# Optimization experiments

Measured on AMD Instinct MI355X. Metric: run time of the kernel, lower is better.

The kernel has to match this reference:

```python
"""Hybrid decoder block with parallel head groups (Hymba-style integration).

Each layer: sandwich-normalised single mixer sub-layer whose mixing width is split
into two head groups fed by ONE combined input projection:
  group A: chunked causal gMLP spatial gating (8 heads x 128 ch, chunks of 128 positions)
  group B: Griffin RG-LRU (width-4 causal depthwise conv + real-gated linear recurrence,
           8 block-diagonal gate blocks of 128 ch)
Each branch is multiplied by its own SiLU gate path (Mamba-block widening), RMS-normalised
per branch (Hymba branch norm / scale), concatenated and sent through ONE output projection.
After the post-norm residual add, a Gemma-3n style per-layer input embedding p[l] is
projected to D_MODEL, gated by sigmoid(W h), and added to the residual.

Inputs:  x (BATCH, SEQ, D_MODEL), p (DEPTH, BATCH, SEQ, 256), per-layer weights stacked on DEPTH.
Output:  (BATCH, SEQ, D_MODEL).
"""
import jax, jax.numpy as jnp
from jax import lax

D_MODEL = 2048
BATCH = 4
SEQ = 8192
DEPTH = 1

D_MIX = D_MODEL
D_GMLP = D_MIX // 2
D_LRU = D_MIX - D_GMLP
CHUNK = 128
GMLP_HEAD_DIM = 128
N_GMLP_HEADS = D_GMLP // GMLP_HEAD_DIM
LRU_BLOCK = 128
N_LRU_BLOCKS = D_LRU // LRU_BLOCK
CONV_WIDTH = 4
LRU_C = 8.0
D_PLE = 256
EPS = 1e-6
D_IN_PROJ = 3 * D_GMLP + 2 * D_LRU


def rmsnorm(x, g):
    xf = x.astype(jnp.float32)
    y = xf * lax.rsqrt(jnp.mean(xf * xf, axis=-1, keepdims=True) + EPS)
    return (y * g.astype(jnp.float32)).astype(x.dtype)


def layernorm(x, g, b):
    xf = x.astype(jnp.float32)
    mu = jnp.mean(xf, axis=-1, keepdims=True)
    xc = xf - mu
    y = xc * lax.rsqrt(jnp.mean(xc * xc, axis=-1, keepdims=True) + EPS)
    return (y * g.astype(jnp.float32) + b.astype(jnp.float32)).astype(x.dtype)


def gmlp_branch(u, v, ln_g, ln_b, w_s, b_s):
    bsz, s, _ = v.shape
    u = jax.nn.gelu(u)
    v = layernorm(jax.nn.gelu(v), ln_g, ln_b)
    vc = v.reshape(bsz, s // CHUNK, CHUNK, N_GMLP_HEADS, GMLP_HEAD_DIM)
    causal = jnp.tril(jnp.ones((CHUNK, CHUNK), dtype=bool))
    w = jnp.where(causal[None], w_s, jnp.zeros_like(w_s))
    mixed = jnp.einsum('hts,bcshd->bcthd', w, vc) + jnp.transpose(b_s)[None, None, :, :, None]
    return u * mixed.reshape(bsz, s, D_GMLP)


def _lin_rec_combine(left, right):
    a_l, b_l = left
    a_r, b_r = right
    return a_l * a_r, a_r * b_l + b_r


def rglru_branch(xb, conv_w, conv_b, w_a, b_a, w_x, b_x, lam):
    bsz, s, c = xb.shape
    xc = lax.conv_general_dilated(
        xb, conv_w, window_strides=(1,), padding=[(CONV_WIDTH - 1, 0)],
        dimension_numbers=('NWC', 'WIO', 'NWC'), feature_group_count=c) + conv_b
    xh = xc.reshape(bsz, s, N_LRU_BLOCKS, LRU_BLOCK)
    r = jax.nn.sigmoid(jnp.einsum('bshi,hij->bshj', xh, w_a) + b_a).reshape(bsz, s, c)
    i = jax.nn.sigmoid(jnp.einsum('bshi,hij->bshj', xh, w_x) + b_x).reshape(bsz, s, c)
    log_a = -LRU_C * r.astype(jnp.float32) * jax.nn.softplus(-lam.astype(jnp.float32))
    a = jnp.exp(log_a)
    mult = jnp.sqrt(-jnp.expm1(2.0 * log_a))
    is_first = (jnp.arange(s) == 0)[None, :, None]
    mult = jnp.where(is_first, jnp.ones_like(mult), mult)
    bt = mult * (i * xc).astype(jnp.float32)
    _, h = lax.associative_scan(_lin_rec_combine, (a, bt), axis=1)
    return h.astype(xb.dtype)


def setup_inputs(seed: int = 0) -> dict:
    key = jax.random.key(seed)
    ks = jax.random.split(key, 24)
    f32 = jnp.float32
    n = lambda k, shape, scale: jax.random.normal(k, shape, f32) * scale
    gain = lambda k, shape: 1.0 + 0.01 * jax.random.normal(k, shape, f32)
    x = jax.random.normal(ks[0], (BATCH, SEQ, D_MODEL), f32)
    p = jax.random.normal(ks[1], (DEPTH, BATCH, SEQ, D_PLE), f32)
    pre_g = gain(ks[2], (DEPTH, D_MODEL))
    w_in = n(ks[3], (DEPTH, D_MODEL, D_IN_PROJ), D_MODEL ** -0.5)
    gmlp_ln_g = gain(ks[4], (DEPTH, D_GMLP))
    gmlp_ln_b = n(ks[5], (DEPTH, D_GMLP), 0.01)
    gmlp_ws = n(ks[6], (DEPTH, N_GMLP_HEADS, CHUNK, CHUNK), CHUNK ** -0.5)
    gmlp_bs = gain(ks[7], (DEPTH, N_GMLP_HEADS, CHUNK))
    conv_w = n(ks[8], (DEPTH, CONV_WIDTH, 1, D_LRU), CONV_WIDTH ** -0.5)
    conv_b = n(ks[9], (DEPTH, D_LRU), 0.01)
    w_a = n(ks[10], (DEPTH, N_LRU_BLOCKS, LRU_BLOCK, LRU_BLOCK), LRU_BLOCK ** -0.5)
    b_a = n(ks[11], (DEPTH, N_LRU_BLOCKS, LRU_BLOCK), 0.01)
    w_x = n(ks[12], (DEPTH, N_LRU_BLOCKS, LRU_BLOCK, LRU_BLOCK), LRU_BLOCK ** -0.5)
    b_x = n(ks[13], (DEPTH, N_LRU_BLOCKS, LRU_BLOCK), 0.01)
    a0 = jax.random.uniform(ks[14], (DEPTH, D_LRU), f32, 0.9, 0.999)
    s0 = a0 ** (1.0 / LRU_C)
    lam = jnp.log(s0) - jnp.log1p(-s0)
    gmlp_out_g = gain(ks[15], (DEPTH, D_GMLP))
    lru_out_g = gain(ks[16], (DEPTH, D_LRU))
    w_out = n(ks[17], (DEPTH, D_MIX, D_MODEL), D_MIX ** -0.5)
    post_g = gain(ks[18], (DEPTH, D_MODEL))
    w_pe = n(ks[19], (DEPTH, D_PLE, D_MODEL), D_PLE ** -0.5)
    w_pg = n(ks[20], (DEPTH, D_MODEL, D_MODEL), D_MODEL ** -0.5)
    return {"x": x, "p": p, "pre_g": pre_g, "w_in": w_in, "gmlp_ln_g": gmlp_ln_g,
            "gmlp_ln_b": gmlp_ln_b, "gmlp_ws": gmlp_ws, "gmlp_bs": gmlp_bs,
            "conv_w": conv_w, "conv_b": conv_b, "w_a": w_a, "b_a": b_a, "w_x": w_x,
            "b_x": b_x, "lam": lam, "gmlp_out_g": gmlp_out_g, "lru_out_g": lru_out_g,
            "w_out": w_out, "post_g": post_g, "w_pe": w_pe, "w_pg": w_pg}


def reference(x, p, pre_g, w_in, gmlp_ln_g, gmlp_ln_b, gmlp_ws, gmlp_bs, conv_w, conv_b,
              w_a, b_a, w_x, b_x, lam, gmlp_out_g, lru_out_g, w_out, post_g, w_pe, w_pg):
    h = x
    splits = [D_GMLP, 2 * D_GMLP, 3 * D_GMLP, 3 * D_GMLP + D_LRU]
    for l in range(DEPTH):
        hn = rmsnorm(h, pre_g[l])
        z = hn @ w_in[l]
        u, v, gate_a, xb, gate_b = jnp.split(z, splits, axis=-1)
        ya = gmlp_branch(u, v, gmlp_ln_g[l], gmlp_ln_b[l], gmlp_ws[l], gmlp_bs[l]) * jax.nn.silu(gate_a)
        yb = rglru_branch(xb, conv_w[l], conv_b[l], w_a[l], b_a[l], w_x[l], b_x[l], lam[l]) * jax.nn.silu(gate_b)
        y = jnp.concatenate([rmsnorm(ya, gmlp_out_g[l]), rmsnorm(yb, lru_out_g[l])], axis=-1)
        h = h + rmsnorm(y @ w_out[l], post_g[l])
        h = h + (p[l] @ w_pe[l]) * jax.nn.sigmoid(h @ w_pg[l])
    return h
```

## Files before the change

### kernel.hip

```cpp
#define MK_N_LAUNCHES 1
#define PROBE_DOUBLE 0
#include <hip/hip_runtime.h>
#include <hip/hip_cooperative_groups.h>
#include <cstdio>
#include <cstdint>
namespace cg = cooperative_groups;
namespace pg8 {
#define PG8_LAS __attribute__((address_space(3)))
typedef unsigned short bf16_t;
typedef short bf16x8 __attribute__((ext_vector_type(8)));
typedef float f32x4 __attribute__((ext_vector_type(4)));
typedef unsigned u32x4 __attribute__((ext_vector_type(4)));
constexpr int BM = 256, BK = 64, HALF = 128, HTB = HALF * BK * 2  , STAGE_BYTES = 8 * HTB, NXCD = 8, WGM = 8;

__host__ __device__ __forceinline__ int lds_byte(int r, int c) { const int st = (r >> 4) * 2 + (c >> 5), rr = r & 15, cc = c & 31, ob = rr * 64 + cc * 2; return st * 1024 + (ob ^ (((ob >> 9) & 1) << 5)); }
__host__ __device__ __forceinline__ void stage_rc(int b, int& R, int& C) { const int st = b / 1024, sb = b % 1024, swz = sb ^ (((sb >> 9) & 1) << 5); R = (st >> 1) * 16 + swz / 64; C = (st & 1) * 32 + (swz % 64) / 2; }
__host__ __device__ __forceinline__ int perm32(int rho) { const int n = rho >> 4, i = rho & 15; return 8 * (i >> 2) + 4 * n + (i & 3); }

struct Unit { int pm, pn; };
struct Gemm { const bf16_t* A; const bf16_t* Bt; int M, N, K; };

struct StaticOrder {
    int nM, nN, nwg, G, c;
    __host__ __device__ void init(int M, int N, int G_, int c_) { nM = M / BM; nN = N / BM; nwg = nM * nN; G = G_; c = c_; }
    __host__ __device__ bool next(int i, Unit& u) const {
        const long L = (long)i * G + c; if (L >= nwg) return false;
        int wgid = (int)L; { const int q = nwg / NXCD, r = nwg % NXCD, xcd = wgid % NXCD, off = wgid / NXCD; wgid = (xcd < r ? xcd * (q + 1) : r * (q + 1) + (xcd - r) * q) + off; }
        const int nig = WGM * nN, gid = wgid / nig, fm = gid * WGM, gsz = (nM - fm) < WGM ? (nM - fm) : WGM;
        u.pm = fm + ((wgid % nig) % gsz); u.pn = (wgid % nig) / gsz; return true;
    }
    __device__ __forceinline__ void a_ready(const Unit&) const {}
    __device__ __forceinline__ void done(const Unit&) const {}
};

__device__ __forceinline__ unsigned cvt_pk_bf16(float lo, float hi) { unsigned r; asm volatile("v_cvt_pk_bf16_f32 %0, %1, %2" : "=v"(r) : "v"(lo), "v"(hi)); return r; }
typedef float f32x2 __attribute__((ext_vector_type(2)));
typedef unsigned u32x2 __attribute__((ext_vector_type(2)));
__device__ __forceinline__ float fast_sigmoid(float x) { return __builtin_amdgcn_rcpf(1.0f + __expf(-x)); }

struct EpiPlain {
    static constexpr bool PERM = true, AFTER_DRAIN = false, MIDSCALE = false;
    bf16_t* O; int ldc;
    __device__ __forceinline__ void operator()(const f32x4 (&acc)[2][2][4][2], const Unit& u, int wr, int wc, int fr, int fq) const {
        const int row0 = u.pm * BM + wr * 64 + fr, col0 = u.pn * BM + wc * 32 + 8 * fq;
#pragma unroll
        for (int ai = 0; ai < 2; ++ai)
#pragma unroll
            for (int m = 0; m < 4; ++m) { bf16_t* rowp = O + (size_t)(row0 + ai * HALF + m * 16) * ldc + col0;
#pragma unroll
                for (int bj = 0; bj < 2; ++bj) { const f32x4 v0 = acc[ai][bj][m][0], v1 = acc[ai][bj][m][1];
                    u32x4 w; w.x = cvt_pk_bf16(v0[0], v0[1]); w.y = cvt_pk_bf16(v0[2], v0[3]); w.z = cvt_pk_bf16(v1[0], v1[1]); w.w = cvt_pk_bf16(v1[2], v1[3]);
                    *(u32x4*)(rowp + bj * HALF) = w; } }
    }
};

struct EpiZ {
    static constexpr bool PERM = true, AFTER_DRAIN = false, MIDSCALE = false;
    bf16_t* Z; int ldc; f32x2* vst;
    __device__ __forceinline__ void operator()(const f32x4 (&acc)[2][2][4][2], const Unit& u, int wr, int wc, int fr, int fq) const {
        const int row0 = u.pm * BM + wr * 64 + fr, col0 = u.pn * BM + wc * 32 + 8 * fq;
        const int grp = u.pn >> 2;
#pragma unroll
        for (int ai = 0; ai < 2; ++ai)
#pragma unroll
            for (int m = 0; m < 4; ++m) { const int row = row0 + ai * HALF + m * 16; bf16_t* rowp = Z + (size_t)row * ldc + col0;
                float s = 0.f, q = 0.f;
#pragma unroll
                for (int bj = 0; bj < 2; ++bj) { f32x4 v[2] = {acc[ai][bj][m][0], acc[ai][bj][m][1]};
                    if (grp != 3) {
#pragma unroll
                        for (int n = 0; n < 2; ++n)
#pragma unroll
                            for (int j = 0; j < 4; ++j) { const float x = v[n][j]; const float a = (grp < 2) ? 1.5957691216f * (x + 0.044715f * x * x * x) : x; v[n][j] = x * fast_sigmoid(a); }
                    }
                    if (grp == 1) {
#pragma unroll
                        for (int n = 0; n < 2; ++n)
#pragma unroll
                            for (int j = 0; j < 4; ++j) { s += v[n][j]; q += v[n][j] * v[n][j]; }
                    }
                    u32x4 w; w.x = cvt_pk_bf16(v[0][0], v[0][1]); w.y = cvt_pk_bf16(v[0][2], v[0][3]); w.z = cvt_pk_bf16(v[1][0], v[1][1]); w.w = cvt_pk_bf16(v[1][2], v[1][3]);
                    *(u32x4*)(rowp + bj * HALF) = w; }
                if (grp == 1) { s += __shfl_xor(s, 16); s += __shfl_xor(s, 32); q += __shfl_xor(q, 16); q += __shfl_xor(q, 32);
                    if (fq == 0) vst[(size_t)row * 16 + (u.pn - 4) * 4 + wc] = (f32x2){s, q}; }
            }
    }
};

struct EpiO {
    static constexpr bool PERM = true, AFTER_DRAIN = false, MIDSCALE = true;
    bf16_t* O; int ldc; float* sso; const PG8_LAS f32x2* rr; mutable int ui;
    __device__ __forceinline__ void midscale(f32x4 (&acc)[2][2][4][2], int wr, int fr) const {
#pragma unroll
        for (int ai = 0; ai < 2; ++ai)
#pragma unroll
            for (int m = 0; m < 4; ++m) { const float s = rr[ui * 256 + ai * HALF + wr * 64 + m * 16 + fr].x;
#pragma unroll
                for (int bj = 0; bj < 2; ++bj)
#pragma unroll
                    for (int n = 0; n < 2; ++n) acc[ai][bj][m][n] *= s; }
    }
    __device__ __forceinline__ void operator()(const f32x4 (&acc)[2][2][4][2], const Unit& u, int wr, int wc, int fr, int fq) const {
        const int row0 = u.pm * BM + wr * 64 + fr, col0 = u.pn * BM + wc * 32 + 8 * fq;
#pragma unroll
        for (int ai = 0; ai < 2; ++ai)
#pragma unroll
            for (int m = 0; m < 4; ++m) { const int row = row0 + ai * HALF + m * 16; bf16_t* rowp = O + (size_t)row * ldc + col0;
                const float s = rr[ui * 256 + ai * HALF + wr * 64 + m * 16 + fr].y;
                float q = 0.f;
#pragma unroll
                for (int bj = 0; bj < 2; ++bj) { const f32x4 v0 = acc[ai][bj][m][0] * s, v1 = acc[ai][bj][m][1] * s;
#pragma unroll
                    for (int j = 0; j < 4; ++j) { q += v0[j] * v0[j]; q += v1[j] * v1[j]; }
                    u32x4 w; w.x = cvt_pk_bf16(v0[0], v0[1]); w.y = cvt_pk_bf16(v0[2], v0[3]); w.z = cvt_pk_bf16(v1[0], v1[1]); w.w = cvt_pk_bf16(v1[2], v1[3]);
                    *(u32x4*)(rowp + bj * HALF) = w; }
                q += __shfl_xor(q, 16); q += __shfl_xor(q, 32);
                if (fq == 0) sso[(size_t)row * 32 + u.pn * 4 + wc] = q;
            }
        ++ui;
    }
};

struct EpiOut {
    static constexpr bool PERM = false, AFTER_DRAIN = false, MIDSCALE = false;
    float* out; const float* x; const bf16_t* o; const bf16_t* pe; const float* rstd; const float* pg; int ldc;
    __device__ __forceinline__ void operator()(const f32x4 (&acc)[2][2][4][2], const Unit& u, int wr, int wc, int fr, int fq) const {
        const int row0 = u.pm * BM + wr * 64 + fr, col0 = u.pn * BM + wc * 32 + 4 * fq;
#pragma unroll
        for (int ai = 0; ai < 2; ++ai)
#pragma unroll
            for (int m = 0; m < 4; ++m) { const int row = row0 + ai * HALF + m * 16; const size_t off = (size_t)row * ldc + col0; const float rs = rstd[row];
#pragma unroll
                for (int bj = 0; bj < 2; ++bj)
#pragma unroll
                    for (int n = 0; n < 2; ++n) { const size_t o2 = off + bj * HALF + n * 16;
                        const f32x4 xv = *(const f32x4*)(x + o2); const u32x2 ow = *(const u32x2*)(o + o2); const u32x2 pw = *(const u32x2*)(pe + o2);
                        const f32x4 gv = *(const f32x4*)(pg + col0 + bj * HALF + n * 16); const f32x4 a = acc[ai][bj][m][n];
                        f32x4 r;
                        r[0] = xv[0] + __uint_as_float(ow.x << 16) * rs * gv[0] + __uint_as_float(pw.x << 16) * fast_sigmoid(a[0]);
                        r[1] = xv[1] + __uint_as_float(ow.x & 0xffff0000u) * rs * gv[1] + __uint_as_float(pw.x & 0xffff0000u) * fast_sigmoid(a[1]);
                        r[2] = xv[2] + __uint_as_float(ow.y << 16) * rs * gv[2] + __uint_as_float(pw.y << 16) * fast_sigmoid(a[2]);
                        r[3] = xv[3] + __uint_as_float(ow.y & 0xffff0000u) * rs * gv[3] + __uint_as_float(pw.y & 0xffff0000u) * fast_sigmoid(a[3]);
                        *(f32x4*)(out + o2) = r; }
                asm volatile("" ::: "memory"); }
    }
};

template <class Epi, class Sched, bool ALIGN_EPI = false, bool SP2 = false>
__device__ __forceinline__ void gemm_phase(PG8_LAS unsigned char* lds, const Gemm g, const Sched& S, const Epi& E, int tid_in) {
    int tid_ = tid_in; asm volatile("" : "+v"(tid_));
    const int tid = tid_, wid = __builtin_amdgcn_readfirstlane(tid >> 6), lane = tid & 63, wr = wid >> 2, wc = wid & 3, fr = lane & 15, fq = lane >> 4;
    const int K = g.K, nt = K / BK;
    unsigned voffA[2], voffB[2];
#pragma unroll
    for (int i = 0; i < 2; ++i) { int R, C; stage_rc(tid * 16 + i * 8192, R, C); const int Rb = Epi::PERM ? ((R & ~31) + perm32(R & 31)) : R;
        voffA[i] = (unsigned)(R * K + C) * 2u; voffB[i] = (unsigned)(Rb * K + C) * 2u; }
    const size_t kstep = (size_t)(BK * 2);
    const size_t hstep = (size_t)HALF * K * 2;
    const size_t tstep = 2 * hstep;
    const unsigned ldsw = (unsigned)wid * 1024u;
    const int aoff = lds_byte(wr * 64 + fr, fq * 8), boff = lds_byte(wc * 32 + fr, fq * 8);
#define PG8_SA(b, h) (((b) * 2 + (h)) * HTB)
#define PG8_SB(b, h) ((4 + (b) * 2 + (h)) * HTB)
#define PG8_STAGE(bufoff, gbase, voff) do { _Pragma("unroll") for (int _i = 0; _i < 2; ++_i) \
        __builtin_amdgcn_global_load_lds((const unsigned*)((const char*)(gbase) + (voff)[_i]), (PG8_LAS unsigned*)(lds + (bufoff) + ldsw + _i * 8192), 16, 0, 0); } while (0)
#define PG8_LDA(dst, b, h) do { _Pragma("unroll") for (int m = 0; m < 4; ++m) _Pragma("unroll") for (int k = 0; k < 2; ++k) dst[m][k] = *(const PG8_LAS bf16x8*)(lds + PG8_SA(b, h) + aoff + m * 2048 + k * 1024); } while (0)
#define PG8_LDB(dst, b, h) do { _Pragma("unroll") for (int n = 0; n < 2; ++n) _Pragma("unroll") for (int k = 0; k < 2; ++k) dst[n][k] = *(const PG8_LAS bf16x8*)(lds + PG8_SB(b, h) + boff + n * 2048 + k * 1024); } while (0)
#define PG8_MMA(ai, bj, At, Bt) do { __builtin_amdgcn_s_setprio(1); _Pragma("unroll") for (int m = 0; m < 4; ++m) _Pragma("unroll") for (int n = 0; n < 2; ++n) _Pragma("unroll") for (int k = 0; k < 2; ++k) \
        acc[ai][bj][m][n] = __builtin_amdgcn_mfma_f32_16x16x32_bf16(Bt[n][k], At[m][k], acc[ai][bj][m][n], 0, 0, 0); __builtin_amdgcn_s_setprio(0); } while (0)
#define PG8_WAIT_V(n) asm volatile("s_waitcnt vmcnt(" #n ")" ::: "memory")
#define PG8_WAIT_L(n) asm volatile("s_waitcnt lgkmcnt(" #n ")" ::: "memory")
#define PG8_BAR __builtin_amdgcn_s_barrier()
#define PG8_SCHED __builtin_amdgcn_sched_barrier(0)
    Unit cur, nxt; int ui = 0;
    if (!S.next(0, cur)) return;
    f32x4 acc[2][2][4][2];
#pragma unroll
    for (int a = 0; a < 2; ++a)
#pragma unroll
        for (int b = 0; b < 2; ++b)
#pragma unroll
            for (int m = 0; m < 4; ++m)
#pragma unroll
                for (int n = 0; n < 2; ++n) acc[a][b][m][n] = (f32x4){0.f, 0.f, 0.f, 0.f};
    bf16x8 At[4][2], B0[2][2], B1[2][2];
    const char* cA = (const char*)g.A + (size_t)cur.pm * tstep; const char* cB = (const char*)g.Bt + (size_t)cur.pn * tstep;
    S.a_ready(cur);
    if constexpr (SP2) {
        PG8_STAGE(PG8_SB(0, 0), cB, voffB); PG8_STAGE(PG8_SB(0, 1), cB + hstep, voffB); PG8_STAGE(PG8_SA(0, 0), cA, voffA); PG8_STAGE(PG8_SA(0, 1), cA + hstep, voffA);
        if (wr == 1) PG8_BAR;
        PG8_WAIT_V(2); PG8_BAR;
        PG8_STAGE(PG8_SB(1, 0), cB + kstep, voffB); PG8_STAGE(PG8_SA(1, 0), cA + kstep, voffA); PG8_STAGE(PG8_SB(1, 1), cB + hstep + kstep, voffB);
        PG8_WAIT_V(6); PG8_BAR;
    } else {
        PG8_STAGE(PG8_SB(0, 0), cB, voffB); PG8_STAGE(PG8_SA(0, 0), cA, voffA); PG8_STAGE(PG8_SB(0, 1), cB + hstep, voffB); PG8_STAGE(PG8_SA(0, 1), cA + hstep, voffA);
        if (wr == 1) PG8_BAR;
        PG8_WAIT_V(4); PG8_BAR;
        PG8_STAGE(PG8_SB(1, 0), cB + kstep, voffB); PG8_STAGE(PG8_SA(1, 0), cA + kstep, voffA); PG8_STAGE(PG8_SB(1, 1), cB + hstep + kstep, voffB);
        PG8_WAIT_V(6); PG8_BAR;
    }
    for (;;) {
        const bool has_next = S.next(ui + 1, nxt);
        const char* nA = has_next ? (const char*)g.A + (size_t)nxt.pm * tstep : cA; const char* nB = has_next ? (const char*)g.Bt + (size_t)nxt.pn * tstep : cB;
        for (int t = 0; t < nt; t += 2) {
            const bool last = (t == nt - 2);
            const char* a1 = cA + (size_t)(t + 1) * kstep;
            const char* a2 = last ? nA : cA + (size_t)(t + 2) * kstep; const char* b2 = last ? nB : cB + (size_t)(t + 2) * kstep;
            const char* a3 = a2 + kstep; const char* b3 = b2 + kstep;
            if (last && has_next) S.a_ready(nxt);
            if constexpr (Epi::MIDSCALE) { if (t == nt / 2) E.midscale(acc, wr, fr); }
            if constexpr (SP2) {
            PG8_LDB(B0, 0, 0); PG8_LDB(B1, 0, 1); PG8_SCHED; PG8_LDA(At, 0, 0); PG8_STAGE(PG8_SA(1, 1), a1 + hstep, voffA);
            PG8_WAIT_V(8); PG8_WAIT_L(0); PG8_BAR; PG8_MMA(0, 0, At, B0); PG8_MMA(0, 1, At, B1); PG8_BAR; PG8_SCHED;
            PG8_LDA(At, 0, 1); PG8_STAGE(PG8_SB(0, 0), b2, voffB); PG8_STAGE(PG8_SB(0, 1), b2 + hstep, voffB); PG8_STAGE(PG8_SA(0, 0), a2, voffA);
            PG8_WAIT_V(8); PG8_WAIT_L(0); PG8_BAR; PG8_MMA(1, 0, At, B0); PG8_MMA(1, 1, At, B1); PG8_BAR; PG8_SCHED;
            PG8_LDB(B0, 1, 0); PG8_LDB(B1, 1, 1); PG8_SCHED; PG8_LDA(At, 1, 0); PG8_STAGE(PG8_SA(0, 1), a2 + hstep, voffA);
            PG8_WAIT_V(8); PG8_WAIT_L(0); PG8_BAR; PG8_MMA(0, 0, At, B0); PG8_MMA(0, 1, At, B1); PG8_BAR; PG8_SCHED;
            PG8_LDA(At, 1, 1); PG8_STAGE(PG8_SB(1, 0), b3, voffB); PG8_STAGE(PG8_SB(1, 1), b3 + hstep, voffB); PG8_STAGE(PG8_SA(1, 0), a3, voffA);
            PG8_WAIT_V(8); PG8_WAIT_L(0); PG8_BAR; PG8_MMA(1, 0, At, B0); PG8_MMA(1, 1, At, B1); PG8_BAR; PG8_SCHED;
            } else {
            PG8_LDB(B0, 0, 0); PG8_SCHED; PG8_LDA(At, 0, 0); PG8_STAGE(PG8_SA(1, 1), a1 + hstep, voffA);
            PG8_WAIT_L(8); PG8_BAR; PG8_WAIT_L(0); PG8_MMA(0, 0, At, B0); PG8_BAR; PG8_SCHED;
            PG8_LDB(B1, 0, 1); PG8_STAGE(PG8_SB(0, 0), b2, voffB);
            PG8_BAR; PG8_WAIT_L(0); PG8_MMA(0, 1, At, B1); PG8_BAR;
            PG8_LDA(At, 0, 1); PG8_STAGE(PG8_SA(0, 0), a2, voffA);
            PG8_BAR; PG8_WAIT_L(0); PG8_MMA(1, 0, At, B0); PG8_BAR; PG8_SCHED;
            PG8_STAGE(PG8_SB(0, 1), b2 + hstep, voffB);
            PG8_WAIT_V(6); PG8_BAR; PG8_MMA(1, 1, At, B1); PG8_BAR;
            PG8_LDB(B0, 1, 0); PG8_SCHED; PG8_LDA(At, 1, 0); PG8_STAGE(PG8_SA(0, 1), a2 + hstep, voffA);
            PG8_WAIT_L(8); PG8_BAR; PG8_WAIT_L(0); PG8_MMA(0, 0, At, B0); PG8_BAR; PG8_SCHED;
            PG8_LDB(B1, 1, 1); PG8_STAGE(PG8_SB(1, 0), b3, voffB);
            PG8_BAR; PG8_WAIT_L(0); PG8_MMA(0, 1, At, B1); PG8_BAR;
            PG8_LDA(At, 1, 1); PG8_STAGE(PG8_SA(1, 0), a3, voffA);
            PG8_BAR; PG8_WAIT_L(0); PG8_MMA(1, 0, At, B0); PG8_BAR; PG8_SCHED;
            PG8_STAGE(PG8_SB(1, 1), b3 + hstep, voffB);
            PG8_WAIT_V(6); PG8_BAR; PG8_MMA(1, 1, At, B1); PG8_BAR;
            }
        }
        if constexpr (ALIGN_EPI) { if (wr == 0) PG8_BAR; }
        if constexpr (!Epi::AFTER_DRAIN) { E(acc, cur, wr, wc, fr, fq); S.done(cur); }
        if (!has_next) break;
#pragma unroll
        for (int a = 0; a < 2; ++a)
#pragma unroll
            for (int b = 0; b < 2; ++b)
#pragma unroll
                for (int m = 0; m < 4; ++m)
#pragma unroll
                    for (int n = 0; n < 2; ++n) acc[a][b][m][n] = (f32x4){0.f, 0.f, 0.f, 0.f};
        cur = nxt; cA = nA; cB = nB; ++ui;
        if constexpr (ALIGN_EPI) { if (wr == 1) PG8_BAR; }
    }
    PG8_WAIT_V(0);
    if constexpr (!ALIGN_EPI) { if (wr == 0) PG8_BAR; }
    PG8_BAR;
    if constexpr (Epi::AFTER_DRAIN) { E.fused(acc, cur, wr, wc, fr, fq, lds, wid, lane); S.done(cur); }
#undef PG8_SA
#undef PG8_SB
#undef PG8_STAGE
#undef PG8_LDA
#undef PG8_LDB
#undef PG8_MMA
#undef PG8_WAIT_V
#undef PG8_WAIT_L
#undef PG8_BAR
#undef PG8_SCHED
}
}

constexpr int BATCH = 4, SEQ = 8192, DM = 2048, M = BATCH * SEQ, DG = 1024, DL = 1024, NZ = 5120, DP = 256, CHK = 128, NH = 8;
constexpr float EPS = 1e-6f;
constexpr int NWAVES = 8, NTHR = NWAVES * 64;
#ifndef MK_N_LAUNCHES
#define MK_N_LAUNCHES 1
#endif
constexpr int N_PHASES = 8;
#ifndef PROBE_DOUBLE
#define PROBE_DOUBLE 0
#endif
#define REPS(k) for (int rep_ = 0; rep_ < 1 + ((PROBE_DOUBLE >> (k)) & 1); ++rep_)

constexpr size_t MiB = 1u << 20;
constexpr size_t WS_WIN = 2 * MiB;
constexpr size_t WS_WOUT = 22 * MiB;
constexpr size_t WS_WPG = 30 * MiB;
constexpr size_t WS_WPE = 38 * MiB;
constexpr size_t WS_WA = 39 * MiB;
constexpr size_t WS_WX = WS_WA + 256 * 1024;
constexpr size_t WS_WSM = WS_WX + 256 * 1024;
constexpr size_t WS_VST = 40 * MiB;
constexpr size_t WS_SSA = 44 * MiB;
constexpr size_t WS_SSB = 45 * MiB;
constexpr size_t WS_SSO = 46 * MiB;
constexpr size_t WS_AGG = 50 * MiB;
constexpr size_t WS_RSTD = 52 * MiB;
constexpr size_t WS_A1 = 64 * MiB;
constexpr size_t WS_PBF = 192 * MiB;
constexpr size_t WS_PE = 208 * MiB;
constexpr size_t WS_Z = 336 * MiB;
constexpr size_t WS_Y = 656 * MiB;
constexpr size_t WS_O = 784 * MiB;
constexpr size_t WS_END = 912 * MiB;

constexpr int LDS_BYTES = 147456;
constexpr int IMG0 = 0, IMG1 = 32768, IMG2 = 65536, IMG3 = 98304, MISC = 131072;
constexpr int MISC_STAT = MISC, MISC_PART = MISC + 1024, MISC_CPART = MISC + 5120;

#define LAS __attribute__((address_space(3)))
typedef unsigned short bf16;
typedef unsigned char uchar;
typedef float f32x4 __attribute__((ext_vector_type(4)));
typedef float f32x2 __attribute__((ext_vector_type(2)));
typedef unsigned u32x4 __attribute__((ext_vector_type(4)));
typedef unsigned u32x2 __attribute__((ext_vector_type(2)));
typedef short bf16x8 __attribute__((ext_vector_type(8)));

__device__ __forceinline__ unsigned f2bf(float f) { unsigned u = __builtin_bit_cast(unsigned, f); return (u + 0x7fffu + ((u >> 16) & 1u)) >> 16; }
__device__ __forceinline__ unsigned pk2(float lo, float hi) { unsigned r; asm("v_cvt_pk_bf16_f32 %0, %1, %2" : "=v"(r) : "v"(lo), "v"(hi)); return r; }
__device__ __forceinline__ float bflo(unsigned w) { return __uint_as_float(w << 16); }
__device__ __forceinline__ float bfhi(unsigned w) { return __uint_as_float(w & 0xffff0000u); }
__device__ __forceinline__ float wave_sum(float v) {
#pragma unroll
    for (int o = 1; o < 64; o <<= 1) v += __shfl_xor(v, o);
    return v;
}
__device__ __forceinline__ float sigmoidf_(float x) { return __builtin_amdgcn_rcpf(1.0f + __expf(-x)); }

struct Args { const float* in[21]; float* out; unsigned char* ws; int ph_lo, ph_hi; };
typedef const __attribute__((address_space(4))) Args* ArgP;
struct Frame {
    LAS uchar* lds;
    int tid, lane, wave, G, bid;
    int wv;
    ArgP ap;
};
#define PHASE_BEGIN(F) do { int w_ = (F).wv; unsigned z_ = 0u; ArgP a_ = (ArgP)__builtin_amdgcn_kernarg_segment_ptr(); asm volatile("" : "+s"(w_), "+s"(a_), "+s"(z_)); \
    const int l_ = (int)__builtin_amdgcn_mbcnt_hi(~0u, __builtin_amdgcn_mbcnt_lo(~0u, z_));     \
    (F).lane = l_; (F).wave = w_; (F).tid = w_ * 64 + l_; (F).ap = a_; } while (0)

__device__ __forceinline__ void p0_transpose_item(const float* W, int K, int N, bf16* WT, LAS float* scr, int item, int lane, const float* ks0, const float* ks1, int ksplit) {
    const int nblk = N / 32, kb = item / nblk, nb = item % nblk, k0 = 64 * kb, n0 = 32 * nb;
#pragma unroll 8
    for (int i = 0; i < 32; ++i) { const int kk = 2 * i + (lane >> 5); float v = W[(size_t)(k0 + kk) * N + n0 + (lane & 31)];
        if (ks0) { const int k = k0 + kk; v *= (k < ksplit) ? ks0[k] : ks1[k - ksplit]; }
        scr[kk * 33 + (lane & 31)] = v; }
    asm volatile("s_waitcnt lgkmcnt(0)" ::: "memory");
    const int c = lane & 7;
#pragma unroll
    for (int j = 0; j < 4; ++j) { const int n = (lane >> 3) + 8 * j; const LAS float* s = scr + (8 * c) * 33 + n;
        u32x4 o; o.x = pk2(s[0 * 33], s[1 * 33]); o.y = pk2(s[2 * 33], s[3 * 33]); o.z = pk2(s[4 * 33], s[5 * 33]); o.w = pk2(s[6 * 33], s[7 * 33]);
        *(u32x4*)(WT + (size_t)(n0 + n) * K + k0 + 8 * c) = o; }
    asm volatile("s_waitcnt lgkmcnt(0)" ::: "memory");
}

__device__ __forceinline__ void p0_prologue(Frame& F) {
    LAS float* scr = (LAS float*)(F.lds + F.wave * 16384);
    const int gw = F.bid * NWAVES + F.wave, NGW = F.G * NWAVES;
    const float* w_in = F.ap->in[3]; const float* w_out = F.ap->in[17]; const float* w_pe = F.ap->in[19]; const float* w_pg = F.ap->in[20];
    const float* w_a = F.ap->in[10]; const float* w_x = F.ap->in[12];
    bf16* WIN = (bf16*)(((uchar*)F.ap->ws) + WS_WIN); bf16* WOUT = (bf16*)(((uchar*)F.ap->ws) + WS_WOUT); bf16* WPG = (bf16*)(((uchar*)F.ap->ws) + WS_WPG); bf16* WPE = (bf16*)(((uchar*)F.ap->ws) + WS_WPE);
    bf16* WA = (bf16*)(((uchar*)F.ap->ws) + WS_WA); bf16* WX = (bf16*)(((uchar*)F.ap->ws) + WS_WX); bf16* WSM = (bf16*)(((uchar*)F.ap->ws) + WS_WSM);
    constexpr int I_IN = (DM / 64) * (NZ / 32), I_OUT = (DM / 64) * (DM / 32), I_PG = I_OUT, I_PE = (DP / 64) * (DM / 32), I_SM = 16 * 8;
    constexpr int NITEMS = I_IN + I_OUT + I_PG + I_PE + I_SM;
    for (int it = gw; it < NITEMS; it += NGW) {
        int r = it;
        if (r < I_IN) { p0_transpose_item(w_in, DM, NZ, WIN, scr, r, F.lane, nullptr, nullptr, 0); continue; } r -= I_IN;
        if (r < I_OUT) { p0_transpose_item(w_out, DM, DM, WOUT, scr, r, F.lane, F.ap->in[15], F.ap->in[16], DG); continue; } r -= I_OUT;
        if (r < I_PG) { p0_transpose_item(w_pg, DM, DM, WPG, scr, r, F.lane, nullptr, nullptr, 0); continue; } r -= I_PG;
        if (r < I_PE) { p0_transpose_item(w_pe, DP, DM, WPE, scr, r, F.lane, nullptr, nullptr, 0); continue; } r -= I_PE;
        { const int mat = r >> 3, sub = r & 7;
          const float* src = (mat < 8 ? w_a : w_x) + (size_t)(mat & 7) * 16384; bf16* dst = (mat < 8 ? WA : WX) + (size_t)(mat & 7) * 16384;
          p0_transpose_item(src, 128, 128, dst, scr, sub, F.lane, nullptr, nullptr, 0); }
    }
    { const float* ws_ = F.ap->in[6]; const int gt = F.bid * NTHR + F.tid, NGT = F.G * NTHR;
      for (int i = gt; i < NH * CHK * CHK / 2; i += NGT) { const int e = 2 * i, s = e & 127, t = (e >> 7) & 127; const f32x2 v = *(const f32x2*)(ws_ + e);
          ((unsigned*)WSM)[i] = pk2(s <= t ? v.x : 0.f, (s + 1) <= t ? v.y : 0.f); } }
    { const float* x = F.ap->in[0]; const float* pg = F.ap->in[2]; bf16* A1 = (bf16*)(((uchar*)F.ap->ws) + WS_A1);
      for (int m = gw; m < M; m += NGW) {
          const f32x4* xr = (const f32x4*)(x + (size_t)m * DM) + F.lane; f32x4 v[8]; float ss = 0.f;
#pragma unroll
          for (int j = 0; j < 8; ++j) { v[j] = xr[64 * j]; ss += (v[j].x * v[j].x + v[j].y * v[j].y) + (v[j].z * v[j].z + v[j].w * v[j].w); }
          const float rstd = 1.0f / sqrtf(wave_sum(ss) * (1.0f / DM) + EPS);
          u32x2* o8 = (u32x2*)(A1 + (size_t)m * DM) + F.lane;
#pragma unroll
          for (int j = 0; j < 8; ++j) { const f32x4 g = ((const f32x4*)pg)[F.lane + 64 * j];
              u32x2 o; o.x = pk2(v[j].x * rstd * g.x, v[j].y * rstd * g.y); o.y = pk2(v[j].z * rstd * g.z, v[j].w * rstd * g.w); o8[64 * j] = o; }
      } }
    { const float* p = F.ap->in[1]; bf16* PB = (bf16*)(((uchar*)F.ap->ws) + WS_PBF); const size_t gt = (size_t)F.bid * NTHR + F.tid, NGT = (size_t)F.G * NTHR;
      for (size_t i = gt; i < (size_t)M * DP / 8; i += NGT) { const f32x4 a = ((const f32x4*)p)[2 * i], b = ((const f32x4*)p)[2 * i + 1];
          u32x4 o; o.x = pk2(a.x, a.y); o.y = pk2(a.z, a.w); o.z = pk2(b.x, b.y); o.w = pk2(b.z, b.w); ((u32x4*)PB)[i] = o; } }
}

__device__ __forceinline__ int sw16(int row) { return (row ^ (row >> 3)) & 15; }
__device__ __forceinline__ int img_off(int row, int chunk) { return row * 256 + ((chunk ^ sw16(row)) << 4); }
__device__ __forceinline__ void load_img(LAS uchar* img, const bf16* src, int tid) {
#pragma unroll
    for (int i = 0; i < 4; ++i) { const int q = tid + NTHR * i, row = q >> 4, ch = q & 15; const u32x4 v = *(const u32x4*)(src + row * 128 + ch * 8); *(LAS u32x4*)(img + img_off(row, ch)) = v; }
}
#define DPP_F(oldv, srcv, ctrl) __builtin_bit_cast(float, __builtin_amdgcn_update_dpp(__builtin_bit_cast(int, (float)(oldv)), __builtin_bit_cast(int, (float)(srcv)), (ctrl), 0xf, 0xf, false))

__device__ __forceinline__ void gmlp_unit(Frame& F, int c, int h) {
    const int tid = F.tid, lane = F.lane, w = F.wave, fr = lane & 15, fq = lane >> 4;
    const int t0 = c * CHK, tg4 = tid >> 4, cg = tid & 15;
    const bf16* Z = (const bf16*)(((uchar*)F.ap->ws) + WS_Z); bf16* Y = (bf16*)(((uchar*)F.ap->ws) + WS_Y);
    const f32x2* vst = (const f32x2*)(((uchar*)F.ap->ws) + WS_VST); float* SSA = (float*)(((uchar*)F.ap->ws) + WS_SSA);
    LAS f32x2* stat = (LAS f32x2*)(F.lds + MISC_STAT); LAS float* part = (LAS float*)(F.lds + MISC_PART);
    u32x4 gv[4], uu[4], gg[4];
#pragma unroll
    for (int j = 0; j < 4; ++j) { const bf16* zr = Z + (size_t)(t0 + 4 * tg4 + j) * NZ + 128 * h + 8 * cg;
        uu[j] = *(const u32x4*)zr; gv[j] = *(const u32x4*)(zr + DG); gg[j] = *(const u32x4*)(zr + 2 * DG); }
    if (tid < 128) { const f32x2* vp = vst + (size_t)(t0 + tid) * 16; float s = 0.f, q = 0.f;
#pragma unroll
        for (int k = 0; k < 16; ++k) { const f32x2 v = vp[k]; s += v.x; q += v.y; }
        const float mean = s * (1.0f / DG); float var = q * (1.0f / DG) - mean * mean; var = var > 0.f ? var : 0.f;
        stat[tid] = (f32x2){mean, 1.0f / sqrtf(var + EPS)}; }
    __syncthreads();
    {
        const float* lg = F.ap->in[4] + 128 * h + 8 * cg; const float* lb = F.ap->in[5] + 128 * h + 8 * cg;
        const f32x4 g0 = *(const f32x4*)lg, g1 = *(const f32x4*)(lg + 4), b0 = *(const f32x4*)lb, b1 = *(const f32x4*)(lb + 4);
        const float gsc[8] = {g0.x, g0.y, g0.z, g0.w, g1.x, g1.y, g1.z, g1.w}, bsc[8] = {b0.x, b0.y, b0.z, b0.w, b1.x, b1.y, b1.z, b1.w};
        float nv[4][8];
#pragma unroll
        for (int j = 0; j < 4; ++j) { const f32x2 st = stat[4 * tg4 + j]; const unsigned wv[4] = {gv[j].x, gv[j].y, gv[j].z, gv[j].w};
#pragma unroll
            for (int k = 0; k < 4; ++k) { nv[j][2 * k] = (bflo(wv[k]) - st.x) * st.y * gsc[2 * k] + bsc[2 * k]; nv[j][2 * k + 1] = (bfhi(wv[k]) - st.x) * st.y * gsc[2 * k + 1] + bsc[2 * k + 1]; } }
#pragma unroll
        for (int cc = 0; cc < 8; ++cc) { const int d = 8 * cg + cc; u32x2 o; o.x = pk2(nv[0][cc], nv[1][cc]); o.y = pk2(nv[2][cc], nv[3][cc]);
            *(LAS u32x2*)(F.lds + IMG0 + d * 256 + (((tg4 >> 1) ^ sw16(d)) << 4) + (tg4 & 1) * 8) = o; }
#pragma unroll
        for (int j = 0; j < 4; ++j) { *(LAS u32x4*)(F.lds + IMG2 + img_off(4 * tg4 + j, cg)) = uu[j]; *(LAS u32x4*)(F.lds + IMG3 + img_off(4 * tg4 + j, cg)) = gg[j]; }
    }
    __syncthreads();
    f32x4 acc[8];
#pragma unroll
    for (int T = 0; T < 8; ++T) acc[T] = (f32x4){0.f, 0.f, 0.f, 0.f};
    bf16x8 af[4];
#pragma unroll
    for (int kk = 0; kk < 4; ++kk) af[kk] = *(const LAS bf16x8*)(F.lds + IMG0 + img_off(16 * w + fr, 4 * kk + fq));
#pragma unroll
    for (int T = 0; T < 8; ++T)
#pragma unroll
        for (int kk = 0; kk <= (T >> 1); ++kk) { const bf16x8 bfr = *(const LAS bf16x8*)(F.lds + IMG1 + img_off(16 * T + fr, 4 * kk + fq));
            acc[T] = __builtin_amdgcn_mfma_f32_16x16x32_bf16(af[kk], bfr, acc[T], 0, 0, 0); }
    const float* bs = F.ap->in[7] + h * CHK;
#pragma unroll
    for (int T = 0; T < 8; ++T) { const int t = 16 * T + fr; const float bsv = bs[t];
        const int o = img_off(t, 2 * w + (fq >> 1)) + (fq & 1) * 8;
        const u32x2 uw = *(const LAS u32x2*)(F.lds + IMG2 + o), gw = *(const LAS u32x2*)(F.lds + IMG3 + o);
        const float y0 = bflo(uw.x) * (acc[T][0] + bsv) * bflo(gw.x), y1 = bfhi(uw.x) * (acc[T][1] + bsv) * bfhi(gw.x);
        const float y2 = bflo(uw.y) * (acc[T][2] + bsv) * bflo(gw.y), y3 = bfhi(uw.y) * (acc[T][3] + bsv) * bfhi(gw.y);
        float q = (y0 * y0 + y1 * y1) + (y2 * y2 + y3 * y3);
        u32x2 ow; ow.x = pk2(y0, y1); ow.y = pk2(y2, y3);
        *(u32x2*)(Y + (size_t)(t0 + t) * DM + 128 * h + 16 * w + 4 * fq) = ow;
        q += __shfl_xor(q, 16); q += __shfl_xor(q, 32);
        if (fq == 0) part[w * 128 + t] = q; }
    __syncthreads();
    if (tid < 128) { float s = 0.f;
#pragma unroll
        for (int k = 0; k < 8; ++k) s += part[k * 128 + tid];
        SSA[(size_t)(t0 + tid) * 8 + h] = s; }
}

template <bool APPLY>
__device__ __forceinline__ void lru_unit(Frame& F, int c, int h) {
    const int tid = F.tid, lane = F.lane, w = F.wave, fr = lane & 15, fq = lane >> 4;
    const int t0 = c * CHK, tseq0 = t0 & (SEQ - 1), tg4 = tid >> 4, cg = tid & 15;
    const bf16* Z = (const bf16*)(((uchar*)F.ap->ws) + WS_Z); bf16* Y = (bf16*)(((uchar*)F.ap->ws) + WS_Y);
    f32x2* AGG = (f32x2*)(((uchar*)F.ap->ws) + WS_AGG); float* SSB = (float*)(((uchar*)F.ap->ws) + WS_SSB);
    LAS float* part = (LAS float*)(F.lds + MISC_PART); LAS f32x2* cpart = (LAS f32x2*)(F.lds + MISC_CPART);
    u32x4 xb[7], gg[4];
#pragma unroll
    for (int k = 0; k < 7; ++k) { const int trel = 4 * tg4 - 3 + k;
        if (tseq0 + trel >= 0) xb[k] = *(const u32x4*)(Z + (size_t)(t0 + trel) * NZ + 3 * DG + 128 * h + 8 * cg); else xb[k] = (u32x4){0u, 0u, 0u, 0u}; }
    if (APPLY) {
#pragma unroll
        for (int j = 0; j < 4; ++j) gg[j] = *(const u32x4*)(Z + (size_t)(t0 + 4 * tg4 + j) * NZ + 4 * DG + 128 * h + 8 * cg);
        const int ch = tid & 127, pt = tid >> 7, cs = c & 63, cb0 = c - cs; const int lo = 16 * pt, hi = (16 * pt + 16 < cs) ? 16 * pt + 16 : cs;
        float A = 1.f, B = 0.f;
        for (int cc = lo; cc < hi; ++cc) { const f32x2 ab = AGG[(size_t)(cb0 + cc) * DL + 128 * h + ch]; B = ab.x * B + ab.y; A = ab.x * A; }
        cpart[pt * 128 + ch] = (f32x2){A, B};
    }
    {
        const float* cw = F.ap->in[8] + 128 * h + 8 * cg; const float* cbp = F.ap->in[9] + 128 * h + 8 * cg;
        float wk[4][8], cbv[8];
#pragma unroll
        for (int k = 0; k < 4; ++k) { const f32x4 a = *(const f32x4*)(cw + k * DL), b = *(const f32x4*)(cw + k * DL + 4);
            wk[k][0] = a.x; wk[k][1] = a.y; wk[k][2] = a.z; wk[k][3] = a.w; wk[k][4] = b.x; wk[k][5] = b.y; wk[k][6] = b.z; wk[k][7] = b.w; }
        { const f32x4 a = *(const f32x4*)cbp, b = *(const f32x4*)(cbp + 4); cbv[0] = a.x; cbv[1] = a.y; cbv[2] = a.z; cbv[3] = a.w; cbv[4] = b.x; cbv[5] = b.y; cbv[6] = b.z; cbv[7] = b.w; }
        float xc[4][8];
#pragma unroll
        for (int j = 0; j < 4; ++j)
#pragma unroll
            for (int e = 0; e < 8; ++e) xc[j][e] = cbv[e];
#pragma unroll
        for (int k = 0; k < 7; ++k) { const unsigned wv[4] = {xb[k].x, xb[k].y, xb[k].z, xb[k].w};
#pragma unroll
            for (int e2 = 0; e2 < 4; ++e2) { const float lo_ = bflo(wv[e2]), hi_ = bfhi(wv[e2]);
#pragma unroll
                for (int j = 0; j < 4; ++j) { const int kw = k - j; if (kw >= 0 && kw < 4) { xc[j][2 * e2] += wk[kw][2 * e2] * lo_; xc[j][2 * e2 + 1] += wk[kw][2 * e2 + 1] * hi_; } } } }
#pragma unroll
        for (int j = 0; j < 4; ++j) { u32x4 o; o.x = pk2(xc[j][0], xc[j][1]); o.y = pk2(xc[j][2], xc[j][3]); o.z = pk2(xc[j][4], xc[j][5]); o.w = pk2(xc[j][6], xc[j][7]);
            *(LAS u32x4*)(F.lds + IMG0 + img_off(4 * tg4 + j, cg)) = o;
            if (APPLY) *(LAS u32x4*)(F.lds + IMG3 + img_off(4 * tg4 + j, cg)) = gg[j]; }
    }
    __syncthreads();
    f32x4 accA[8], accX[8];
#pragma unroll
    for (int T = 0; T < 8; ++T) { accA[T] = (f32x4){0.f, 0.f, 0.f, 0.f}; accX[T] = (f32x4){0.f, 0.f, 0.f, 0.f}; }
    {
        bf16x8 afa[4], afx[4];
#pragma unroll
        for (int kk = 0; kk < 4; ++kk) { afa[kk] = *(const LAS bf16x8*)(F.lds + IMG1 + img_off(16 * w + fr, 4 * kk + fq)); afx[kk] = *(const LAS bf16x8*)(F.lds + IMG2 + img_off(16 * w + fr, 4 * kk + fq)); }
#pragma unroll
        for (int T = 0; T < 8; ++T)
#pragma unroll
            for (int kk = 0; kk < 4; ++kk) { const bf16x8 bfr = *(const LAS bf16x8*)(F.lds + IMG0 + img_off(16 * T + fr, 4 * kk + fq));
                accA[T] = __builtin_amdgcn_mfma_f32_16x16x32_bf16(afa[kk], bfr, accA[T], 0, 0, 0);
                accX[T] = __builtin_amdgcn_mfma_f32_16x16x32_bf16(afx[kk], bfr, accX[T], 0, 0, 0); }
    }
    const int chl = 16 * w + 4 * fq;
    float ba[4], bx[4], sp[4], H[4], Ap[4];
    { const f32x4 a = *(const f32x4*)(F.ap->in[11] + 128 * h + chl), b = *(const f32x4*)(F.ap->in[13] + 128 * h + chl), lm = *(const f32x4*)(F.ap->in[14] + 128 * h + chl);
      ba[0] = a.x; ba[1] = a.y; ba[2] = a.z; ba[3] = a.w; bx[0] = b.x; bx[1] = b.y; bx[2] = b.z; bx[3] = b.w;
      const float lmv[4] = {lm.x, lm.y, lm.z, lm.w};
#pragma unroll
      for (int r = 0; r < 4; ++r) { const float xx = -lmv[r]; const float spl = (xx > 0.f ? xx : 0.f) + log1pf(__expf(-fabsf(xx)));
          sp[r] = -8.0f * 1.44269504f * spl; ba[r] *= -1.44269504f; bx[r] *= -1.44269504f; } }
#pragma unroll
    for (int r = 0; r < 4; ++r) { H[r] = 0.f; Ap[r] = 1.f; }
    if (APPLY) {
#pragma unroll
        for (int r = 0; r < 4; ++r) { float hh = 0.f;
#pragma unroll
            for (int p = 0; p < 4; ++p) { const f32x2 ab = cpart[p * 128 + chl + r]; hh = ab.x * hh + ab.y; }
            H[r] = hh; } }
#pragma unroll
    for (int T = 0; T < 8; ++T) { const int t = 16 * T + fr; const bool first = (tseq0 + t) == 0;
        const int o = img_off(t, 2 * w + (fq >> 1)) + (fq & 1) * 8;
        const u32x2 xw = *(const LAS u32x2*)(F.lds + IMG0 + o);
        const float xcv[4] = {bflo(xw.x), bfhi(xw.x), bflo(xw.y), bfhi(xw.y)};
        float gvv[4] = {0.f, 0.f, 0.f, 0.f};
        if (APPLY) { const u32x2 gw = *(const LAS u32x2*)(F.lds + IMG3 + o); gvv[0] = bflo(gw.x); gvv[1] = bfhi(gw.x); gvv[2] = bflo(gw.y); gvv[3] = bfhi(gw.y); }
        float yv[4];
#pragma unroll
        for (int r = 0; r < 4; ++r) {
            const float rg = __builtin_amdgcn_rcpf(1.0f + __builtin_amdgcn_exp2f(__builtin_fmaf(accA[T][r], -1.44269504f, ba[r])));
            const float ig = __builtin_amdgcn_rcpf(1.0f + __builtin_amdgcn_exp2f(__builtin_fmaf(accX[T][r], -1.44269504f, bx[r])));
            const float a = __builtin_amdgcn_exp2f(sp[r] * rg);
            const float m2 = __builtin_fmaf(-a, a, 1.0f);
            const float mult = first ? 1.0f : __builtin_amdgcn_sqrtf(m2);
            float A = a, B = mult * (ig * xcv[r]);
            { float Aq, Bq;
              Aq = DPP_F(1.0f, A, 0x111); Bq = DPP_F(0.0f, B, 0x111); B = A * Bq + B; A = A * Aq;
              Aq = DPP_F(1.0f, A, 0x112); Bq = DPP_F(0.0f, B, 0x112); B = A * Bq + B; A = A * Aq;
              Aq = DPP_F(1.0f, A, 0x114); Bq = DPP_F(0.0f, B, 0x114); B = A * Bq + B; A = A * Aq;
              Aq = DPP_F(1.0f, A, 0x118); Bq = DPP_F(0.0f, B, 0x118); B = A * Bq + B; A = A * Aq; }
            const float At = DPP_F(0.0f, A, 0x15F), Bt = DPP_F(0.0f, B, 0x15F);
            const float hv = A * H[r] + B;
            H[r] = At * H[r] + Bt; Ap[r] = Ap[r] * At;
            yv[r] = hv * gvv[r];
        }
        if (APPLY) {
            float q = (yv[0] * yv[0] + yv[1] * yv[1]) + (yv[2] * yv[2] + yv[3] * yv[3]);
            u32x2 ow; ow.x = pk2(yv[0], yv[1]); ow.y = pk2(yv[2], yv[3]);
            *(u32x2*)(Y + (size_t)(t0 + t) * DM + DG + 128 * h + chl) = ow;
            q += __shfl_xor(q, 16); q += __shfl_xor(q, 32);
            if (fq == 0) part[w * 128 + t] = q;
        }
    }
    if (!APPLY) { if (fr == 0) {
#pragma unroll
        for (int r = 0; r < 4; ++r) AGG[(size_t)c * DL + 128 * h + chl + r] = (f32x2){Ap[r], H[r]}; } }
    __syncthreads();
    if (APPLY) { if (tid < 128) { float s = 0.f;
#pragma unroll
        for (int k = 0; k < 8; ++k) s += part[k * 128 + tid];
        SSB[(size_t)(t0 + tid) * 8 + h] = s; } }
}

#define XB_TMO      128
#define XB_XCNT(j)  (256  + 64 * (j))
#define XB_XSUB(j)  (1280 + 64 * (j))
#define XB_XGEN(j)  (2304 + 64 * (j))
#define XB_TOP      3328
#define XB_TOPGEN   3392
#define XCD_BAR_WORDS 3456
#define XB_SPIN_CAP (1u << 18)
constexpr int LDS_BARST = MISC + 15 * 1024;
__device__ __forceinline__ unsigned xb_ld(unsigned* p)              { return __hip_atomic_load(p, __ATOMIC_RELAXED, __HIP_MEMORY_SCOPE_AGENT); }
__device__ __forceinline__ unsigned xb_add(unsigned* p, unsigned v) { return __hip_atomic_fetch_add(p, v, __ATOMIC_RELAXED, __HIP_MEMORY_SCOPE_AGENT); }
__device__ __forceinline__ unsigned xb_xcc_id() { return (unsigned)__builtin_amdgcn_s_getreg((3 << 11) | 20) & 0xFu; }
#define XB_SPIN(cond, bar) do { unsigned _sp = 0; while (cond) { __builtin_amdgcn_s_sleep(1); \
    if ((++_sp & 255u) == 0u) { if (xb_ld(&(bar)[XB_TMO])) break; if (_sp > XB_SPIN_CAP) { atomicAdd(&(bar)[XB_TMO], 1u); break; } } } } while (0)
__device__ __forceinline__ void xcd_barrier_complete(unsigned* bar, unsigned x, unsigned& nloc, unsigned& nx) {
    const unsigned G = gridDim.x;
    unsigned sum, cnt, mine, sp = 0u;
    for (;;) {
        sum = 0u; cnt = 0u; mine = 0u;
#pragma unroll
        for (unsigned j = 0; j < 16; ++j) { const unsigned c = xb_ld(&bar[XB_XCNT(j)]); sum += c; cnt += (c > 0u) ? 1u : 0u; mine = (j == x) ? c : mine; }
        if (sum == G) break;
        __builtin_amdgcn_s_sleep(1);
        if ((++sp & 255u) == 0u) { if (xb_ld(&bar[XB_TMO])) break; if (sp > XB_SPIN_CAP) { atomicAdd(&bar[XB_TMO], 1u); break; } }
    }
    nloc = mine > 0u ? mine : 1u; nx = cnt > 0u ? cnt : 1u;
}
__device__ __forceinline__ void xcd_barrier(unsigned* bar, volatile LAS unsigned* st, int tid) {
    asm volatile("s_waitcnt vmcnt(0)" ::: "memory");
    __syncthreads();
    if (tid == 0) {
        const unsigned x = xb_xcc_id();
        __builtin_amdgcn_s_waitcnt(0);
        unsigned nloc = st[0], nx = st[1];
        if (nloc == 0u) { xcd_barrier_complete(bar, x, nloc, nx); st[0] = nloc; st[1] = nx; }
        const unsigned old = xb_add(&bar[XB_XSUB(x)], 1u);
        const unsigned gen = old / nloc;
        if (old + 1u == (gen + 1u) * nloc) {
            __builtin_amdgcn_fence(__ATOMIC_RELEASE, "agent");
            asm volatile("s_waitcnt vmcnt(0)" ::: "memory");
            const unsigned og = xb_add(&bar[XB_TOP], 1u);
            const unsigned tg = og / nx;
            if (og + 1u == (tg + 1u) * nx) xb_add(&bar[XB_TOPGEN], 1u);
            else XB_SPIN(xb_ld(&bar[XB_TOPGEN]) == tg, bar);
            __builtin_amdgcn_fence(__ATOMIC_ACQUIRE, "agent");
            xb_add(&bar[XB_XGEN(x)], 1u);
            asm volatile("s_waitcnt vmcnt(0)" ::: "memory");
        } else {
            XB_SPIN(xb_ld(&bar[XB_XGEN(x)]) == gen, bar);
            __builtin_amdgcn_fence(__ATOMIC_ACQUIRE, "agent");
            asm volatile("s_waitcnt vmcnt(0)" ::: "memory");
        }
    }
    __syncthreads();
}

__global__ void __launch_bounds__(NTHR, 2) mk_fwd(Args args_unused) {
    extern __shared__ __attribute__((aligned(16))) unsigned char lds_raw[];
    Frame F;
    F.lds = (LAS uchar*)lds_raw; F.G = gridDim.x; F.bid = blockIdx.x; F.wv = __builtin_amdgcn_readfirstlane((int)threadIdx.x >> 6);
    PHASE_BEGIN(F);
    const int lo = F.ap->ph_lo, hi = F.ap->ph_hi;
#define IN(k) (lo <= (k) && (k) < hi)
#if MK_N_LAUNCHES == 1
#define SEAM(k) do { if (IN(k) && IN((k) + 1)) { PHASE_BEGIN(F); xcd_barrier((unsigned*)F.ap->ws, (volatile LAS unsigned*)(F.lds + LDS_BARST), F.tid); } } while (0)
#else
#define SEAM(k) do { } while (0)
#endif
#define WSB(off) ((bf16*)((uchar*)F.ap->ws + (off)))
#define WSF(off) ((float*)((uchar*)F.ap->ws + (off)))

    if (F.tid < 2) ((volatile LAS unsigned*)(F.lds + LDS_BARST))[F.tid] = 0u;
    if (IN(0)) {
#if MK_N_LAUNCHES == 1
        if (F.bid == 0) { unsigned* bw = (unsigned*)F.ap->ws; for (int i = F.tid; i < 4096; i += NTHR) __hip_atomic_store(bw + i, 0u, __ATOMIC_RELAXED, __HIP_MEMORY_SCOPE_AGENT); }
#endif
        REPS(0) { p0_prologue(F); __syncthreads(); } }
#if MK_N_LAUNCHES == 1
    cg::this_grid().sync();
    PHASE_BEGIN(F);
    if (F.tid == 0) (void)xb_add((unsigned*)F.ap->ws + XB_XCNT(xb_xcc_id()), 1u);
#endif
    if (IN(1)) REPS(1) {
        PHASE_BEGIN(F);
        { pg8::Gemm g{WSB(WS_A1), WSB(WS_WIN), M, NZ, DM}; pg8::StaticOrder S; S.init(M, NZ, F.G, F.bid);
          pg8::EpiZ E{WSB(WS_Z), NZ, (pg8::f32x2*)WSF(WS_VST)};
          pg8::gemm_phase<pg8::EpiZ, pg8::StaticOrder, true, true>(F.lds, g, S, E, F.tid); }
        PHASE_BEGIN(F);
        { pg8::Gemm g{WSB(WS_PBF), WSB(WS_WPE), M, DM, DP}; pg8::StaticOrder S; S.init(M, DM, F.G, F.bid);
          pg8::EpiPlain E{WSB(WS_PE), DM};
          pg8::gemm_phase<pg8::EpiPlain, pg8::StaticOrder, true, true>(F.lds, g, S, E, F.tid); }
    }
    SEAM(1);
    if (IN(2)) REPS(2) {
        PHASE_BEGIN(F);
        int cur = -1;
        for (int u = F.bid; u < 2048; u += F.G) { const int h = u & 7, c = u >> 3;
            if (h != cur) { __syncthreads(); load_img(F.lds + IMG1, WSB(WS_WSM) + (size_t)h * 16384, F.tid); cur = h; }
            gmlp_unit(F, c, h); }
        PHASE_BEGIN(F);
        cur = -1;
        for (int u = F.bid; u < 2048; u += F.G) { const int h = u & 7, c = u >> 3;
            if (h != cur) { __syncthreads(); load_img(F.lds + IMG1, WSB(WS_WA) + (size_t)h * 16384, F.tid); load_img(F.lds + IMG2, WSB(WS_WX) + (size_t)h * 16384, F.tid); cur = h; }
            lru_unit<false>(F, c, h); }
        __syncthreads();
    }
    SEAM(2);
    if (IN(3)) REPS(3) {
        PHASE_BEGIN(F);
        int cur = -1;
        for (int u = F.bid; u < 2048; u += F.G) { const int h = u & 7, c = u >> 3;
            if (h != cur) { __syncthreads(); load_img(F.lds + IMG1, WSB(WS_WA) + (size_t)h * 16384, F.tid); load_img(F.lds + IMG2, WSB(WS_WX) + (size_t)h * 16384, F.tid); cur = h; }
            lru_unit<true>(F, c, h); }
        __syncthreads();
    }
    SEAM(3);
    if (IN(5)) REPS(5) {
        PHASE_BEGIN(F);
        pg8::StaticOrder S; S.init(M, DM, F.G, F.bid);
        {
            const float* SSA = WSF(WS_SSA); const float* SSB = WSF(WS_SSB); LAS f32x2* rr = (LAS f32x2*)(F.lds + MISC);
            for (int i = 0; i < 4; ++i) { pg8::Unit u; if (!S.next(i, u)) break;
                if (F.tid < 256) { const size_t row = (size_t)u.pm * 256 + F.tid;
                    const f32x4 a0 = *(const f32x4*)(SSA + row * 8), a1 = *(const f32x4*)(SSA + row * 8 + 4), b0 = *(const f32x4*)(SSB + row * 8), b1 = *(const f32x4*)(SSB + row * 8 + 4);
                    const float ra = 1.0f / sqrtf(((a0.x + a0.y) + (a0.z + a0.w) + (a1.x + a1.y) + (a1.z + a1.w)) * (1.0f / DG) + EPS);
                    const float rb = 1.0f / sqrtf(((b0.x + b0.y) + (b0.z + b0.w) + (b1.x + b1.y) + (b1.z + b1.w)) * (1.0f / DL) + EPS);
                    rr[i * 256 + F.tid] = (f32x2){ra / rb, rb}; } }
            __syncthreads();
        }
        pg8::Gemm g{WSB(WS_Y), WSB(WS_WOUT), M, DM, DM};
        pg8::EpiO E{WSB(WS_O), DM, WSF(WS_SSO), (const LAS pg8::f32x2*)(F.lds + MISC), 0};
        pg8::gemm_phase<pg8::EpiO, pg8::StaticOrder, true, true>(F.lds, g, S, E, F.tid);
        __syncthreads();
    }
    SEAM(5);
    if (IN(6)) REPS(6) {
        PHASE_BEGIN(F);
        const float* SSO = WSF(WS_SSO); const float* x = F.ap->in[0]; const float* pg = F.ap->in[18]; const bf16* Ob = WSB(WS_O); bf16* H1 = WSB(WS_A1); float* RS = WSF(WS_RSTD);
        const int gw = F.bid * NWAVES + F.wave, NGW = F.G * NWAVES;
        for (int m = gw; m < M; m += NGW) {
            float s = (F.lane < 32) ? SSO[(size_t)m * 32 + F.lane] : 0.f; s = wave_sum(s);
            const float rstd = 1.0f / sqrtf(s * (1.0f / DM) + EPS);
            if (F.lane == 0) RS[m] = rstd;
            const f32x4* xr = (const f32x4*)(x + (size_t)m * DM) + F.lane; const u32x2* orow = (const u32x2*)(Ob + (size_t)m * DM) + F.lane;
            u32x2* hr = (u32x2*)(H1 + (size_t)m * DM) + F.lane;
#pragma unroll
            for (int j = 0; j < 8; ++j) { const f32x4 xv = xr[64 * j]; const u32x2 ov = orow[64 * j]; const f32x4 g = ((const f32x4*)pg)[F.lane + 64 * j];
                u32x2 hb; hb.x = pk2(xv.x + bflo(ov.x) * rstd * g.x, xv.y + bfhi(ov.x) * rstd * g.y); hb.y = pk2(xv.z + bflo(ov.y) * rstd * g.z, xv.w + bfhi(ov.y) * rstd * g.w); hr[64 * j] = hb; }
        }
    }
    SEAM(6);
    if (IN(7)) {
        PHASE_BEGIN(F);
        pg8::Gemm g{WSB(WS_A1), WSB(WS_WPG), M, DM, DM}; pg8::StaticOrder S; S.init(M, DM, F.G, F.bid);
        pg8::EpiOut E{(float*)F.ap->out, F.ap->in[0], WSB(WS_O), WSB(WS_PE), WSF(WS_RSTD), F.ap->in[18], DM};
        pg8::gemm_phase<pg8::EpiOut, pg8::StaticOrder, true, true>(F.lds, g, S, E, F.tid);
    }
#undef IN
#undef SEAM
}

extern "C" void kernel_launch(void* const* d_in, const int* in_sizes, int n_in, void* d_out, int out_size, void* d_ws, size_t ws_size, hipStream_t stream) {
    static int grid = 0;
    if (grid == 0) {
        if (n_in != 21 || in_sizes[0] != M * DM || out_size != M * DM || ws_size < WS_END) { fprintf(stderr, "kernel_launch: unexpected problem (n_in %d, in0 %d, out %d, ws %zu); nothing launched\n", n_in, n_in > 0 ? in_sizes[0] : -1, out_size, ws_size); grid = -1; return; }
        int dev = 0, cus = 0, per_cu = 0;
        if (hipGetDevice(&dev) != hipSuccess || hipDeviceGetAttribute(&cus, hipDeviceAttributeMultiprocessorCount, dev) != hipSuccess) { fprintf(stderr, "kernel_launch: device query failed\n"); grid = -1; return; }
        if (hipFuncSetAttribute((const void*)mk_fwd, hipFuncAttributeMaxDynamicSharedMemorySize, LDS_BYTES) != hipSuccess) { fprintf(stderr, "kernel_launch: hipFuncSetAttribute failed\n"); grid = -1; return; }
        if (hipOccupancyMaxActiveBlocksPerMultiprocessor(&per_cu, (const void*)mk_fwd, NTHR, LDS_BYTES) != hipSuccess || per_cu < 1) { fprintf(stderr, "kernel_launch: occupancy query says %d blocks per CU\n", per_cu); per_cu = 1; }
        (void)hipGetLastError();
        grid = cus;
    }
    if (grid < 0) return;
    Args a{};
    for (int i = 0; i < 21; ++i) a.in[i] = (const float*)d_in[i];
    a.out = (float*)d_out; a.ws = (unsigned char*)d_ws;
#if MK_N_LAUNCHES == 1
    a.ph_lo = 0; a.ph_hi = N_PHASES;
    void* kargs[] = {&a};
    hipError_t e = hipLaunchCooperativeKernel((const void*)mk_fwd, dim3(grid), dim3(NTHR), kargs, LDS_BYTES, stream);
    if (e != hipSuccess) fprintf(stderr, "kernel_launch: cooperative launch failed: %s (grid %d)\n", hipGetErrorString(e), grid);
#else
    for (int li = 0; li < N_PHASES; ++li) { a.ph_lo = li; a.ph_hi = li + 1;
        hipLaunchKernelGGL(mk_fwd, dim3(grid), dim3(NTHR), LDS_BYTES, stream, a);
        const hipError_t le = hipPeekAtLastError(); if (le != hipSuccess) { fprintf(stderr, "kernel_launch: launch %d failed: %s\n", li, hipGetErrorName(le)); break; } }
#endif
}
```

Before: 1.800 ms.

## Fuse two-pass RG-LRU scan into single pass with chunk flags and prefetch

Measured after the change: 1.684 ms. -6.4%, faster.

```diff
diff --git a/kernel.hip b/kernel.hip
--- a/kernel.hip
+++ b/kernel.hip
@@ -398,184 +398,248 @@
     for (int i = 0; i < 4; ++i) { const int q = tid + NTHR * i, row = q >> 4, ch = q & 15; const u32x4 v = *(const u32x4*)(src + row * 128 + ch * 8); *(LAS u32x4*)(img + img_off(row, ch)) = v; }
 }
 #define DPP_F(oldv, srcv, ctrl) __builtin_bit_cast(float, __builtin_amdgcn_update_dpp(__builtin_bit_cast(int, (float)(oldv)), __builtin_bit_cast(int, (float)(srcv)), (ctrl), 0xf, 0xf, false))
-
-__device__ __forceinline__ void gmlp_unit(Frame& F, int c, int h) {
-    const int tid = F.tid, lane = F.lane, w = F.wave, fr = lane & 15, fq = lane >> 4;
-    const int t0 = c * CHK, tg4 = tid >> 4, cg = tid & 15;
-    const bf16* Z = (const bf16*)(((uchar*)F.ap->ws) + WS_Z); bf16* Y = (bf16*)(((uchar*)F.ap->ws) + WS_Y);
-    const f32x2* vst = (const f32x2*)(((uchar*)F.ap->ws) + WS_VST); float* SSA = (float*)(((uchar*)F.ap->ws) + WS_SSA);
+constexpr int CW_FLAG = 4096;
+constexpr int CW_TMO2 = 6400;
+constexpr int CTL_WORDS = 8192;
+
+struct GmlpPref { u32x4 gv[4], uu[4], gg[4]; f32x4 st[8]; };
+__device__ __forceinline__ void gmlp_prefetch(Frame& F, int tid, int c, int h, GmlpPref& R) {
+    const int tg4 = tid >> 4, cg = tid & 15, t0 = c * CHK;
+    const bf16* Z = (const bf16*)((uchar*)F.ap->ws + WS_Z);
+#pragma unroll
+    for (int j = 0; j < 4; ++j) { const bf16* zr = Z + (size_t)(t0 + 4 * tg4 + j) * NZ + 128 * h + 8 * cg;
+        R.uu[j] = *(const u32x4*)zr; R.gv[j] = *(const u32x4*)(zr + DG); R.gg[j] = *(const u32x4*)(zr + 2 * DG); }
+    if (tid < 128) { const f32x4* vp = (const f32x4*)((uchar*)F.ap->ws + WS_VST) + (size_t)(t0 + tid) * 8;
+#pragma unroll
+        for (int k = 0; k < 8; ++k) R.st[k] = vp[k]; }
+}
+__device__ __forceinline__ void gmlp_phase(Frame& F) {
+    const int tid0 = F.tid, w = F.wave;
+    bf16* Y = (bf16*)((uchar*)F.ap->ws + WS_Y); float* SSA = (float*)((uchar*)F.ap->ws + WS_SSA);
     LAS f32x2* stat = (LAS f32x2*)(F.lds + MISC_STAT); LAS float* part = (LAS float*)(F.lds + MISC_PART);
-    u32x4 gv[4], uu[4], gg[4];
-#pragma unroll
-    for (int j = 0; j < 4; ++j) { const bf16* zr = Z + (size_t)(t0 + 4 * tg4 + j) * NZ + 128 * h + 8 * cg;
-        uu[j] = *(const u32x4*)zr; gv[j] = *(const u32x4*)(zr + DG); gg[j] = *(const u32x4*)(zr + 2 * DG); }
-    if (tid < 128) { const f32x2* vp = vst + (size_t)(t0 + tid) * 16; float s = 0.f, q = 0.f;
-#pragma unroll
-        for (int k = 0; k < 16; ++k) { const f32x2 v = vp[k]; s += v.x; q += v.y; }
-        const float mean = s * (1.0f / DG); float var = q * (1.0f / DG) - mean * mean; var = var > 0.f ? var : 0.f;
-        stat[tid] = (f32x2){mean, 1.0f / sqrtf(var + EPS)}; }
+    int cur = -1; float gsc[8], bsc[8], bsv[8];
+    GmlpPref R;
+    int u = F.bid;
+    if (u < 2048) gmlp_prefetch(F, tid0, u >> 3, u & 7, R);
+    for (; u < 2048; u += F.G) { const int h = u & 7, c = u >> 3, t0 = c * CHK;
+        int tid = tid0; asm volatile("" : "+v"(tid));
+        const int lane = tid & 63, fr = lane & 15, fq = lane >> 4, tg4 = tid >> 4, cg = tid & 15;
+        if (h != cur) {
+            __syncthreads(); load_img(F.lds + IMG1, (const bf16*)((uchar*)F.ap->ws + WS_WSM) + (size_t)h * 16384, tid); cur = h;
+            const float* lg = F.ap->in[4] + 128 * h + 8 * cg; const float* lb = F.ap->in[5] + 128 * h + 8 * cg;
+            const f32x4 g0 = *(const f32x4*)lg, g1 = *(const f32x4*)(lg + 4), b0 = *(const f32x4*)lb, b1 = *(const f32x4*)(lb + 4);
+            gsc[0] = g0.x; gsc[1] = g0.y; gsc[2] = g0.z; gsc[3] = g0.w; gsc[4] = g1.x; gsc[5] = g1.y; gsc[6] = g1.z; gsc[7] = g1.w;
+            bsc[0] = b0.x; bsc[1] = b0.y; bsc[2] = b0.z; bsc[3] = b0.w; bsc[4] = b1.x; bsc[5] = b1.y; bsc[6] = b1.z; bsc[7] = b1.w;
+            const float* bs = F.ap->in[7] + h * CHK;
+#pragma unroll
+            for (int T = 0; T < 8; ++T) bsv[T] = bs[16 * T + fr];
+        }
+        if (tid < 128) { float s = 0.f, q = 0.f;
+#pragma unroll
+            for (int k = 0; k < 8; ++k) { s += R.st[k].x + R.st[k].z; q += R.st[k].y + R.st[k].w; }
+            const float mean = s * (1.0f / DG); float var = q * (1.0f / DG) - mean * mean; var = var > 0.f ? var : 0.f;
+            stat[tid] = (f32x2){mean, 1.0f / sqrtf(var + EPS)}; }
+        __syncthreads();
+        {
+            float nv[4][8];
+#pragma unroll
+            for (int j = 0; j < 4; ++j) { const f32x2 st = stat[4 * tg4 + j]; const unsigned wv[4] = {R.gv[j].x, R.gv[j].y, R.gv[j].z, R.gv[j].w};
+#pragma unroll
+                for (int k = 0; k < 4; ++k) { nv[j][2 * k] = (bflo(wv[k]) - st.x) * st.y * gsc[2 * k] + bsc[2 * k]; nv[j][2 * k + 1] = (bfhi(wv[k]) - st.x) * st.y * gsc[2 * k + 1] + bsc[2 * k + 1]; } }
+#pragma unroll
+            for (int cc = 0; cc < 8; ++cc) { const int d = 8 * cg + cc; u32x2 o; o.x = pk2(nv[0][cc], nv[1][cc]); o.y = pk2(nv[2][cc], nv[3][cc]);
+                *(LAS u32x2*)(F.lds + IMG0 + d * 256 + (((tg4 >> 1) ^ sw16(d)) << 4) + (tg4 & 1) * 8) = o; }
+#pragma unroll
+            for (int j = 0; j < 4; ++j) { *(LAS u32x4*)(F.lds + IMG2 + img_off(4 * tg4 + j, cg)) = R.uu[j]; *(LAS u32x4*)(F.lds + IMG3 + img_off(4 * tg4 + j, cg)) = R.gg[j]; }
+        }
+        __syncthreads();
+        { const int un = u + F.G; if (un < 2048) gmlp_prefetch(F, tid, un >> 3, un & 7, R); }
+        f32x4 acc[8];
+#pragma unroll
+        for (int T = 0; T < 8; ++T) acc[T] = (f32x4){0.f, 0.f, 0.f, 0.f};
+        bf16x8 af[4];
+#pragma unroll
+        for (int kk = 0; kk < 4; ++kk) af[kk] = *(const LAS bf16x8*)(F.lds + IMG0 + img_off(16 * w + fr, 4 * kk + fq));
+#pragma unroll
+        for (int T = 0; T < 8; T += 2) {
+#pragma unroll
+            for (int TT = T; TT < T + 2; ++TT)
+#pragma unroll
+                for (int kk = 0; kk <= (TT >> 1); ++kk) { const bf16x8 bfr = *(const LAS bf16x8*)(F.lds + IMG1 + img_off(16 * TT + fr, 4 * kk + fq));
+                    acc[TT] = __builtin_amdgcn_mfma_f32_16x16x32_bf16(af[kk], bfr, acc[TT], 0, 0, 0); }
+            __builtin_amdgcn_sched_barrier(0); }
+#pragma unroll
+        for (int T = 0; T < 8; ++T) { const int t = 16 * T + fr;
+            const int o = img_off(t, 2 * w + (fq >> 1)) + (fq & 1) * 8;
+            const u32x2 uw = *(const LAS u32x2*)(F.lds + IMG2 + o), gw = *(const LAS u32x2*)(F.lds + IMG3 + o);
+            const float y0 = bflo(uw.x) * (acc[T][0] + bsv[T]) * bflo(gw.x), y1 = bfhi(uw.x) * (acc[T][1] + bsv[T]) * bfhi(gw.x);
+            const float y2 = bflo(uw.y) * (acc[T][2] + bsv[T]) * bflo(gw.y), y3 = bfhi(uw.y) * (acc[T][3] + bsv[T]) * bfhi(gw.y);
+            float q = (y0 * y0 + y1 * y1) + (y2 * y2 + y3 * y3);
+            u32x2 ow; ow.x = pk2(y0, y1); ow.y = pk2(y2, y3);
+            *(u32x2*)(Y + (size_t)(t0 + t) * DM + 128 * h + 16 * w + 4 * fq) = ow;
+            q += __shfl_xor(q, 16); q += __shfl_xor(q, 32);
+            if (fq == 0) part[w * 128 + t] = q; }
+        __syncthreads();
+        if (tid < 128) { float s = 0.f;
+#pragma unroll
+            for (int k = 0; k < 8; ++k) s += part[k * 128 + tid];
+            SSA[(size_t)(t0 + tid) * 8 + h] = s; }
+    }
     __syncthreads();
-    {
-        const float* lg = F.ap->in[4] + 128 * h + 8 * cg; const float* lb = F.ap->in[5] + 128 * h + 8 * cg;
-        const f32x4 g0 = *(const f32x4*)lg, g1 = *(const f32x4*)(lg + 4), b0 = *(const f32x4*)lb, b1 = *(const f32x4*)(lb + 4);
-        const float gsc[8] = {g0.x, g0.y, g0.z, g0.w, g1.x, g1.y, g1.z, g1.w}, bsc[8] = {b0.x, b0.y, b0.z, b0.w, b1.x, b1.y, b1.z, b1.w};
-        float nv[4][8];
-#pragma unroll
-        for (int j = 0; j < 4; ++j) { const f32x2 st = stat[4 * tg4 + j]; const unsigned wv[4] = {gv[j].x, gv[j].y, gv[j].z, gv[j].w};
-#pragma unroll
-            for (int k = 0; k < 4; ++k) { nv[j][2 * k] = (bflo(wv[k]) - st.x) * st.y * gsc[2 * k] + bsc[2 * k]; nv[j][2 * k + 1] = (bfhi(wv[k]) - st.x) * st.y * gsc[2 * k + 1] + bsc[2 * k + 1]; } }
-#pragma unroll
-        for (int cc = 0; cc < 8; ++cc) { const int d = 8 * cg + cc; u32x2 o; o.x = pk2(nv[0][cc], nv[1][cc]); o.y = pk2(nv[2][cc], nv[3][cc]);
-            *(LAS u32x2*)(F.lds + IMG0 + d * 256 + (((tg4 >> 1) ^ sw16(d)) << 4) + (tg4 & 1) * 8) = o; }
-#pragma unroll
-        for (int j = 0; j < 4; ++j) { *(LAS u32x4*)(F.lds + IMG2 + img_off(4 * tg4 + j, cg)) = uu[j]; *(LAS u32x4*)(F.lds + IMG3 + img_off(4 * tg4 + j, cg)) = gg[j]; }
-    }
-    __syncthreads();
-    f32x4 acc[8];
-#pragma unroll
-    for (int T = 0; T < 8; ++T) acc[T] = (f32x4){0.f, 0.f, 0.f, 0.f};
-    bf16x8 af[4];
-#pragma unroll
-    for (int kk = 0; kk < 4; ++kk) af[kk] = *(const LAS bf16x8*)(F.lds + IMG0 + img_off(16 * w + fr, 4 * kk + fq));
-#pragma unroll
-    for (int T = 0; T < 8; ++T)
-#pragma unroll
-        for (int kk = 0; kk <= (T >> 1); ++kk) { const bf16x8 bfr = *(const LAS bf16x8*)(F.lds + IMG1 + img_off(16 * T + fr, 4 * kk + fq));
-            acc[T] = __builtin_amdgcn_mfma_f32_16x16x32_bf16(af[kk], bfr, acc[T], 0, 0, 0); }
-    const float* bs = F.ap->in[7] + h * CHK;
-#pragma unroll
-    for (int T = 0; T < 8; ++T) { const int t = 16 * T + fr; const float bsv = bs[t];
-        const int o = img_off(t, 2 * w + (fq >> 1)) + (fq & 1) * 8;
-        const u32x2 uw = *(const LAS u32x2*)(F.lds + IMG2 + o), gw = *(const LAS u32x2*)(F.lds + IMG3 + o);
-        const float y0 = bflo(uw.x) * (acc[T][0] + bsv) * bflo(gw.x), y1 = bfhi(uw.x) * (acc[T][1] + bsv) * bfhi(gw.x);
-        const float y2 = bflo(uw.y) * (acc[T][2] + bsv) * bflo(gw.y), y3 = bfhi(uw.y) * (acc[T][3] + bsv) * bfhi(gw.y);
-        float q = (y0 * y0 + y1 * y1) + (y2 * y2 + y3 * y3);
-        u32x2 ow; ow.x = pk2(y0, y1); ow.y = pk2(y2, y3);
-        *(u32x2*)(Y + (size_t)(t0 + t) * DM + 128 * h + 16 * w + 4 * fq) = ow;
-        q += __shfl_xor(q, 16); q += __shfl_xor(q, 32);
-        if (fq == 0) part[w * 128 + t] = q; }
-    __syncthreads();
-    if (tid < 128) { float s = 0.f;
-#pragma unroll
-        for (int k = 0; k < 8; ++k) s += part[k * 128 + tid];
-        SSA[(size_t)(t0 + tid) * 8 + h] = s; }
-}
-
-template <bool APPLY>
-__device__ __forceinline__ void lru_unit(Frame& F, int c, int h) {
-    const int tid = F.tid, lane = F.lane, w = F.wave, fr = lane & 15, fq = lane >> 4;
-    const int t0 = c * CHK, tseq0 = t0 & (SEQ - 1), tg4 = tid >> 4, cg = tid & 15;
-    const bf16* Z = (const bf16*)(((uchar*)F.ap->ws) + WS_Z); bf16* Y = (bf16*)(((uchar*)F.ap->ws) + WS_Y);
-    f32x2* AGG = (f32x2*)(((uchar*)F.ap->ws) + WS_AGG); float* SSB = (float*)(((uchar*)F.ap->ws) + WS_SSB);
+}
+
+struct LruPref { u32x4 xb[7], gg[4]; };
+constexpr int MISC_CW = MISC + 9728;
+__device__ __forceinline__ void lru_prefetch(Frame& F, int tid, int c, int h, LruPref& R) {
+    const int tg4 = tid >> 4, cg = tid & 15, t0 = c * CHK, tseq0 = t0 & (SEQ - 1);
+    const bf16* Z = (const bf16*)((uchar*)F.ap->ws + WS_Z);
+#pragma unroll
+    for (int k = 0; k < 7; ++k) { const int trel = 4 * tg4 - 3 + k;
+        if (tseq0 + trel >= 0) R.xb[k] = *(const u32x4*)(Z + (size_t)(t0 + trel) * NZ + 3 * DG + 128 * h + 8 * cg); else R.xb[k] = (u32x4){0u, 0u, 0u, 0u}; }
+#pragma unroll
+    for (int j = 0; j < 4; ++j) R.gg[j] = *(const u32x4*)(Z + (size_t)(t0 + 4 * tg4 + j) * NZ + 4 * DG + 128 * h + 8 * cg);
+}
+__device__ __forceinline__ void lru_phase(Frame& F) {
+    const int tid0 = F.tid, w = F.wave;
+    bf16* Y = (bf16*)((uchar*)F.ap->ws + WS_Y); float* SSB = (float*)((uchar*)F.ap->ws + WS_SSB);
+    unsigned long long* AGG = (unsigned long long*)((uchar*)F.ap->ws + WS_AGG);
+    unsigned* ctl = (unsigned*)F.ap->ws;
     LAS float* part = (LAS float*)(F.lds + MISC_PART); LAS f32x2* cpart = (LAS f32x2*)(F.lds + MISC_CPART);
-    u32x4 xb[7], gg[4];
-#pragma unroll
-    for (int k = 0; k < 7; ++k) { const int trel = 4 * tg4 - 3 + k;
-        if (tseq0 + trel >= 0) xb[k] = *(const u32x4*)(Z + (size_t)(t0 + trel) * NZ + 3 * DG + 128 * h + 8 * cg); else xb[k] = (u32x4){0u, 0u, 0u, 0u}; }
-    if (APPLY) {
-#pragma unroll
-        for (int j = 0; j < 4; ++j) gg[j] = *(const u32x4*)(Z + (size_t)(t0 + 4 * tg4 + j) * NZ + 4 * DG + 128 * h + 8 * cg);
-        const int ch = tid & 127, pt = tid >> 7, cs = c & 63, cb0 = c - cs; const int lo = 16 * pt, hi = (16 * pt + 16 < cs) ? 16 * pt + 16 : cs;
-        float A = 1.f, B = 0.f;
-        for (int cc = lo; cc < hi; ++cc) { const f32x2 ab = AGG[(size_t)(cb0 + cc) * DL + 128 * h + ch]; B = ab.x * B + ab.y; A = ab.x * A; }
-        cpart[pt * 128 + ch] = (f32x2){A, B};
-    }
-    {
-        const float* cw = F.ap->in[8] + 128 * h + 8 * cg; const float* cbp = F.ap->in[9] + 128 * h + 8 * cg;
-        float wk[4][8], cbv[8];
-#pragma unroll
-        for (int k = 0; k < 4; ++k) { const f32x4 a = *(const f32x4*)(cw + k * DL), b = *(const f32x4*)(cw + k * DL + 4);
-            wk[k][0] = a.x; wk[k][1] = a.y; wk[k][2] = a.z; wk[k][3] = a.w; wk[k][4] = b.x; wk[k][5] = b.y; wk[k][6] = b.z; wk[k][7] = b.w; }
-        { const f32x4 a = *(const f32x4*)cbp, b = *(const f32x4*)(cbp + 4); cbv[0] = a.x; cbv[1] = a.y; cbv[2] = a.z; cbv[3] = a.w; cbv[4] = b.x; cbv[5] = b.y; cbv[6] = b.z; cbv[7] = b.w; }
-        float xc[4][8];
-#pragma unroll
-        for (int j = 0; j < 4; ++j)
-#pragma unroll
-            for (int e = 0; e < 8; ++e) xc[j][e] = cbv[e];
-#pragma unroll
-        for (int k = 0; k < 7; ++k) { const unsigned wv[4] = {xb[k].x, xb[k].y, xb[k].z, xb[k].w};
-#pragma unroll
-            for (int e2 = 0; e2 < 4; ++e2) { const float lo_ = bflo(wv[e2]), hi_ = bfhi(wv[e2]);
-#pragma unroll
-                for (int j = 0; j < 4; ++j) { const int kw = k - j; if (kw >= 0 && kw < 4) { xc[j][2 * e2] += wk[kw][2 * e2] * lo_; xc[j][2 * e2 + 1] += wk[kw][2 * e2 + 1] * hi_; } } } }
-#pragma unroll
-        for (int j = 0; j < 4; ++j) { u32x4 o; o.x = pk2(xc[j][0], xc[j][1]); o.y = pk2(xc[j][2], xc[j][3]); o.z = pk2(xc[j][4], xc[j][5]); o.w = pk2(xc[j][6], xc[j][7]);
-            *(LAS u32x4*)(F.lds + IMG0 + img_off(4 * tg4 + j, cg)) = o;
-            if (APPLY) *(LAS u32x4*)(F.lds + IMG3 + img_off(4 * tg4 + j, cg)) = gg[j]; }
-    }
-    __syncthreads();
-    f32x4 accA[8], accX[8];
-#pragma unroll
-    for (int T = 0; T < 8; ++T) { accA[T] = (f32x4){0.f, 0.f, 0.f, 0.f}; accX[T] = (f32x4){0.f, 0.f, 0.f, 0.f}; }
-    {
-        bf16x8 afa[4], afx[4];
-#pragma unroll
-        for (int kk = 0; kk < 4; ++kk) { afa[kk] = *(const LAS bf16x8*)(F.lds + IMG1 + img_off(16 * w + fr, 4 * kk + fq)); afx[kk] = *(const LAS bf16x8*)(F.lds + IMG2 + img_off(16 * w + fr, 4 * kk + fq)); }
-#pragma unroll
-        for (int T = 0; T < 8; ++T)
-#pragma unroll
-            for (int kk = 0; kk < 4; ++kk) { const bf16x8 bfr = *(const LAS bf16x8*)(F.lds + IMG0 + img_off(16 * T + fr, 4 * kk + fq));
-                accA[T] = __builtin_amdgcn_mfma_f32_16x16x32_bf16(afa[kk], bfr, accA[T], 0, 0, 0);
-                accX[T] = __builtin_amdgcn_mfma_f32_16x16x32_bf16(afx[kk], bfr, accX[T], 0, 0, 0); }
-    }
-    const int chl = 16 * w + 4 * fq;
-    float ba[4], bx[4], sp[4], H[4], Ap[4];
-    { const f32x4 a = *(const f32x4*)(F.ap->in[11] + 128 * h + chl), b = *(const f32x4*)(F.ap->in[13] + 128 * h + chl), lm = *(const f32x4*)(F.ap->in[14] + 128 * h + chl);
-      ba[0] = a.x; ba[1] = a.y; ba[2] = a.z; ba[3] = a.w; bx[0] = b.x; bx[1] = b.y; bx[2] = b.z; bx[3] = b.w;
-      const float lmv[4] = {lm.x, lm.y, lm.z, lm.w};
-#pragma unroll
-      for (int r = 0; r < 4; ++r) { const float xx = -lmv[r]; const float spl = (xx > 0.f ? xx : 0.f) + log1pf(__expf(-fabsf(xx)));
-          sp[r] = -8.0f * 1.44269504f * spl; ba[r] *= -1.44269504f; bx[r] *= -1.44269504f; } }
-#pragma unroll
-    for (int r = 0; r < 4; ++r) { H[r] = 0.f; Ap[r] = 1.f; }
-    if (APPLY) {
+    int cur = -1;
+    LruPref R;
+    int u = F.bid;
+    if (u < 2048) lru_prefetch(F, tid0, u >> 3, u & 7, R);
+    for (; u < 2048; u += F.G) { const int h = u & 7, c = u >> 3, t0 = c * CHK, tseq0 = t0 & (SEQ - 1);
+        int tid = tid0; asm volatile("" : "+v"(tid));
+        const int lane = tid & 63, fr = lane & 15, fq = lane >> 4, tg4 = tid >> 4, cg = tid & 15;
+        const int chl = 16 * w + 4 * fq;
+        if (h != cur) {
+            __syncthreads(); load_img(F.lds + IMG1, (const bf16*)((uchar*)F.ap->ws + WS_WA) + (size_t)h * 16384, tid); load_img(F.lds + IMG2, (const bf16*)((uchar*)F.ap->ws + WS_WX) + (size_t)h * 16384, tid); cur = h;
+            for (int i = tid; i < 640; i += NTHR) { const int k = i >> 7, chn = i & 127; ((LAS float*)(F.lds + MISC_CW))[i] = (k < 4) ? F.ap->in[8][k * DL + 128 * h + chn] : F.ap->in[9][128 * h + chn]; }
+            __syncthreads(); }
+        const f32x4 pba = *(const f32x4*)(F.ap->in[11] + 128 * h + chl), pbx = *(const f32x4*)(F.ap->in[13] + 128 * h + chl), plm = *(const f32x4*)(F.ap->in[14] + 128 * h + chl);
+        {
+            float xc[4][8], wk[4][8], cbv[8];
+            { const LAS f32x4* cwt = (const LAS f32x4*)(F.lds + MISC_CW) + 2 * cg;
+#pragma unroll
+              for (int k = 0; k < 4; ++k) { const f32x4 a = cwt[k * 32], b = cwt[k * 32 + 1]; wk[k][0] = a.x; wk[k][1] = a.y; wk[k][2] = a.z; wk[k][3] = a.w; wk[k][4] = b.x; wk[k][5] = b.y; wk[k][6] = b.z; wk[k][7] = b.w; }
+              const f32x4 a = cwt[4 * 32], b = cwt[4 * 32 + 1]; cbv[0] = a.x; cbv[1] = a.y; cbv[2] = a.z; cbv[3] = a.w; cbv[4] = b.x; cbv[5] = b.y; cbv[6] = b.z; cbv[7] = b.w; }
+#pragma unroll
+            for (int j = 0; j < 4; ++j)
+#pragma unroll
+                for (int e = 0; e < 8; ++e) xc[j][e] = cbv[e];
+#pragma unroll
+            for (int k = 0; k < 7; ++k) { const unsigned wv[4] = {R.xb[k].x, R.xb[k].y, R.xb[k].z, R.xb[k].w};
+#pragma unroll
+                for (int e2 = 0; e2 < 4; ++e2) { const float lo_ = bflo(wv[e2]), hi_ = bfhi(wv[e2]);
+#pragma unroll
+                    for (int j = 0; j < 4; ++j) { const int kw = k - j; if (kw >= 0 && kw < 4) { xc[j][2 * e2] += wk[kw][2 * e2] * lo_; xc[j][2 * e2 + 1] += wk[kw][2 * e2 + 1] * hi_; } } } }
+#pragma unroll
+            for (int j = 0; j < 4; ++j) { u32x4 o; o.x = pk2(xc[j][0], xc[j][1]); o.y = pk2(xc[j][2], xc[j][3]); o.z = pk2(xc[j][4], xc[j][5]); o.w = pk2(xc[j][6], xc[j][7]);
+                *(LAS u32x4*)(F.lds + IMG0 + img_off(4 * tg4 + j, cg)) = o;
+                *(LAS u32x4*)(F.lds + IMG3 + img_off(4 * tg4 + j, cg)) = R.gg[j]; }
+        }
+        __syncthreads();
+        f32x4 accA[8], accX[8];
+#pragma unroll
+        for (int T = 0; T < 8; ++T) { accA[T] = (f32x4){0.f, 0.f, 0.f, 0.f}; accX[T] = (f32x4){0.f, 0.f, 0.f, 0.f}; }
+        {
+            bf16x8 afa[4], afx[4], b0[4], b1[4];
+#pragma unroll
+            for (int kk = 0; kk < 4; ++kk) { afa[kk] = *(const LAS bf16x8*)(F.lds + IMG1 + img_off(16 * w + fr, 4 * kk + fq)); afx[kk] = *(const LAS bf16x8*)(F.lds + IMG2 + img_off(16 * w + fr, 4 * kk + fq)); }
+#define LRU_LDB(dst, T) do { _Pragma("unroll") for (int kk = 0; kk < 4; ++kk) dst[kk] = *(const LAS bf16x8*)(F.lds + IMG0 + img_off(16 * (T) + fr, 4 * kk + fq)); } while (0)
+#define LRU_MMA(src, T) do { _Pragma("unroll") for (int kk = 0; kk < 4; ++kk) { accA[T] = __builtin_amdgcn_mfma_f32_16x16x32_bf16(afa[kk], src[kk], accA[T], 0, 0, 0); \
+                accX[T] = __builtin_amdgcn_mfma_f32_16x16x32_bf16(afx[kk], src[kk], accX[T], 0, 0, 0); } } while (0)
+            LRU_LDB(b0, 0);
+#pragma unroll
+            for (int T = 0; T < 8; T += 2) {
+                LRU_LDB(b1, T + 1); __builtin_amdgcn_sched_barrier(0); LRU_MMA(b0, T); __builtin_amdgcn_sched_barrier(0);
+                if (T + 2 < 8) LRU_LDB(b0, T + 2);
+                __builtin_amdgcn_sched_barrier(0); LRU_MMA(b1, T + 1); __builtin_amdgcn_sched_barrier(0); }
+#undef LRU_LDB
+#undef LRU_MMA
+        }
+        float P[4], Q[4], ba[4], bx[4], sp[4];
+        { const float av[4] = {pba.x, pba.y, pba.z, pba.w}, bv[4] = {pbx.x, pbx.y, pbx.z, pbx.w}, lmv[4] = {plm.x, plm.y, plm.z, plm.w};
+#pragma unroll
+          for (int r = 0; r < 4; ++r) { const float xx = -lmv[r]; const float spl = (xx > 0.f ? xx : 0.f) + log1pf(__expf(-fabsf(xx)));
+              sp[r] = -8.0f * 1.44269504f * spl; ba[r] = av[r] * -1.44269504f; bx[r] = bv[r] * -1.44269504f; P[r] = 1.f; Q[r] = 0.f; } }
+#pragma unroll
+        for (int T = 0; T < 8; ++T) { const int t = 16 * T + fr; const bool first = (tseq0 + t) == 0;
+            const u32x2 xw = *(const LAS u32x2*)(F.lds + IMG0 + img_off(t, 2 * w + (fq >> 1)) + (fq & 1) * 8);
+            const float xcv[4] = {bflo(xw.x), bfhi(xw.x), bflo(xw.y), bfhi(xw.y)};
+#pragma unroll
+            for (int r = 0; r < 4; ++r) {
+                const float rg = __builtin_amdgcn_rcpf(1.0f + __builtin_amdgcn_exp2f(__builtin_fmaf(accA[T][r], -1.44269504f, ba[r])));
+                const float ig = __builtin_amdgcn_rcpf(1.0f + __builtin_amdgcn_exp2f(__builtin_fmaf(accX[T][r], -1.44269504f, bx[r])));
+                const float a = __builtin_amdgcn_exp2f(sp[r] * rg);
+                const float m2 = __builtin_fmaf(-a, a, 1.0f);
+                const float mult = first ? 1.0f : __builtin_amdgcn_sqrtf(m2);
+                float A = a, B = mult * (ig * xcv[r]);
+                { float Aq, Bq;
+                  Aq = DPP_F(1.0f, A, 0x111); Bq = DPP_F(0.0f, B, 0x111); B = A * Bq + B; A = A * Aq;
+                  Aq = DPP_F(1.0f, A, 0x112); Bq = DPP_F(0.0f, B, 0x112); B = A * Bq + B; A = A * Aq;
+                  Aq = DPP_F(1.0f, A, 0x114); Bq = DPP_F(0.0f, B, 0x114); B = A * Bq + B; A = A * Aq;
+                  Aq = DPP_F(1.0f, A, 0x118); Bq = DPP_F(0.0f, B, 0x118); B = A * Bq + B; A = A * Aq; }
+                const float At = DPP_F(0.0f, A, 0x15F), Bt = DPP_F(0.0f, B, 0x15F);
+                accA[T][r] = A * P[r]; accX[T][r] = A * Q[r] + B;
+                Q[r] = At * Q[r] + Bt; P[r] = At * P[r];
+            }
+            if (T & 1) __builtin_amdgcn_sched_barrier(0);
+        }
+        if (fr == 0) {
+#pragma unroll
+            for (int r = 0; r < 4; ++r) __hip_atomic_store(AGG + (size_t)c * DL + 128 * h + chl + r, ((unsigned long long)__float_as_uint(Q[r]) << 32) | __float_as_uint(P[r]), __ATOMIC_RELAXED, __HIP_MEMORY_SCOPE_AGENT); }
+        asm volatile("s_waitcnt vmcnt(0)" ::: "memory");
+        __syncthreads();
+        if (tid == 0) __hip_atomic_store(ctl + CW_FLAG + c * 8 + h, 1u, __ATOMIC_RELAXED, __HIP_MEMORY_SCOPE_AGENT);
+        const int cs = c & 63, cb0 = c - cs;
+        if (w == 0) {
+            if (cs > 0) { unsigned spins = 0;
+                for (;;) { const unsigned f = (lane < cs) ? __hip_atomic_load(ctl + CW_FLAG + (cb0 + lane) * 8 + h, __ATOMIC_RELAXED, __HIP_MEMORY_SCOPE_AGENT) : 1u;
+                    if (__all(f != 0u)) break;
+                    __builtin_amdgcn_s_sleep(2);
+                    if (++spins > (1u << 20)) { if (lane == 0) __hip_atomic_store(ctl + CW_TMO2, 1u, __ATOMIC_RELAXED, __HIP_MEMORY_SCOPE_AGENT); break; } } }
+            __builtin_amdgcn_fence(__ATOMIC_ACQUIRE, "agent");
+            asm volatile("s_waitcnt vmcnt(0)" ::: "memory");
+        }
+        __syncthreads();
+        {
+            const int ch = tid & 127, pt = tid >> 7; const int lo = 16 * pt, hi = (16 * pt + 16 < cs) ? 16 * pt + 16 : cs;
+            float A = 1.f, B = 0.f;
+#pragma unroll
+            for (int half = 0; half < 2; ++half) { unsigned long long ab[8];
+#pragma unroll
+                for (int i = 0; i < 8; ++i) { ab[i] = 0x3f800000ull; if (lo + 8 * half + i < hi) ab[i] = AGG[(size_t)(cb0 + lo + 8 * half + i) * DL + 128 * h + ch]; }
+#pragma unroll
+                for (int i = 0; i < 8; ++i) { const float ax = __uint_as_float((unsigned)ab[i]), bxv = __uint_as_float((unsigned)(ab[i] >> 32)); B = ax * B + bxv; A = ax * A; } }
+            cpart[pt * 128 + ch] = (f32x2){A, B};
+        }
+        { const int un = u + F.G; if (un < 2048) lru_prefetch(F, tid, un >> 3, un & 7, R); }
+        __syncthreads();
+        float H[4];
 #pragma unroll
         for (int r = 0; r < 4; ++r) { float hh = 0.f;
 #pragma unroll
             for (int p = 0; p < 4; ++p) { const f32x2 ab = cpart[p * 128 + chl + r]; hh = ab.x * hh + ab.y; }
-            H[r] = hh; } }
-#pragma unroll
-    for (int T = 0; T < 8; ++T) { const int t = 16 * T + fr; const bool first = (tseq0 + t) == 0;
-        const int o = img_off(t, 2 * w + (fq >> 1)) + (fq & 1) * 8;
-        const u32x2 xw = *(const LAS u32x2*)(F.lds + IMG0 + o);
-        const float xcv[4] = {bflo(xw.x), bfhi(xw.x), bflo(xw.y), bfhi(xw.y)};
-        float gvv[4] = {0.f, 0.f, 0.f, 0.f};
-        if (APPLY) { const u32x2 gw = *(const LAS u32x2*)(F.lds + IMG3 + o); gvv[0] = bflo(gw.x); gvv[1] = bfhi(gw.x); gvv[2] = bflo(gw.y); gvv[3] = bfhi(gw.y); }
-        float yv[4];
-#pragma unroll
-        for (int r = 0; r < 4; ++r) {
-            const float rg = __builtin_amdgcn_rcpf(1.0f + __builtin_amdgcn_exp2f(__builtin_fmaf(accA[T][r], -1.44269504f, ba[r])));
-            const float ig = __builtin_amdgcn_rcpf(1.0f + __builtin_amdgcn_exp2f(__builtin_fmaf(accX[T][r], -1.44269504f, bx[r])));
-            const float a = __builtin_amdgcn_exp2f(sp[r] * rg);
-            const float m2 = __builtin_fmaf(-a, a, 1.0f);
-            const float mult = first ? 1.0f : __builtin_amdgcn_sqrtf(m2);
-            float A = a, B = mult * (ig * xcv[r]);
-            { float Aq, Bq;
-              Aq = DPP_F(1.0f, A, 0x111); Bq = DPP_F(0.0f, B, 0x111); B = A * Bq + B; A = A * Aq;
-              Aq = DPP_F(1.0f, A, 0x112); Bq = DPP_F(0.0f, B, 0x112); B = A * Bq + B; A = A * Aq;
-              Aq = DPP_F(1.0f, A, 0x114); Bq = DPP_F(0.0f, B, 0x114); B = A * Bq + B; A = A * Aq;
-              Aq = DPP_F(1.0f, A, 0x118); Bq = DPP_F(0.0f, B, 0x118); B = A * Bq + B; A = A * Aq; }
-            const float At = DPP_F(0.0f, A, 0x15F), Bt = DPP_F(0.0f, B, 0x15F);
-            const float hv = A * H[r] + B;
-            H[r] = At * H[r] + Bt; Ap[r] = Ap[r] * At;
-            yv[r] = hv * gvv[r];
-        }
-        if (APPLY) {
-            float q = (yv[0] * yv[0] + yv[1] * yv[1]) + (yv[2] * yv[2] + yv[3] * yv[3]);
-            u32x2 ow; ow.x = pk2(yv[0], yv[1]); ow.y = pk2(yv[2], yv[3]);
+            H[r] = hh; }
+#pragma unroll
+        for (int T = 0; T < 8; ++T) { const int t = 16 * T + fr;
+            const u32x2 gw = *(const LAS u32x2*)(F.lds + IMG3 + img_off(t, 2 * w + (fq >> 1)) + (fq & 1) * 8);
+            const float y0 = (accA[T][0] * H[0] + accX[T][0]) * bflo(gw.x), y1 = (accA[T][1] * H[1] + accX[T][1]) * bfhi(gw.x);
+            const float y2 = (accA[T][2] * H[2] + accX[T][2]) * bflo(gw.y), y3 = (accA[T][3] * H[3] + accX[T][3]) * bfhi(gw.y);
+            float q = (y0 * y0 + y1 * y1) + (y2 * y2 + y3 * y3);
+            u32x2 ow; ow.x = pk2(y0, y1); ow.y = pk2(y2, y3);
             *(u32x2*)(Y + (size_t)(t0 + t) * DM + DG + 128 * h + chl) = ow;
             q += __shfl_xor(q, 16); q += __shfl_xor(q, 32);
-            if (fq == 0) part[w * 128 + t] = q;
-        }
-    }
-    if (!APPLY) { if (fr == 0) {
-#pragma unroll
-        for (int r = 0; r < 4; ++r) AGG[(size_t)c * DL + 128 * h + chl + r] = (f32x2){Ap[r], H[r]}; } }
+            if (fq == 0) part[w * 128 + t] = q; }
+        __syncthreads();
+        if (tid < 128) { float s = 0.f;
+#pragma unroll
+            for (int k = 0; k < 8; ++k) s += part[k * 128 + tid];
+            SSB[(size_t)(t0 + tid) * 8 + h] = s; }
+    }
     __syncthreads();
-    if (APPLY) { if (tid < 128) { float s = 0.f;
-#pragma unroll
-        for (int k = 0; k < 8; ++k) s += part[k * 128 + tid];
-        SSB[(size_t)(t0 + tid) * 8 + h] = s; } }
 }
 
 #define XB_TMO      128
@@ -652,7 +716,7 @@
     if (F.tid < 2) ((volatile LAS unsigned*)(F.lds + LDS_BARST))[F.tid] = 0u;
     if (IN(0)) {
 #if MK_N_LAUNCHES == 1
-        if (F.bid == 0) { unsigned* bw = (unsigned*)F.ap->ws; for (int i = F.tid; i < 4096; i += NTHR) __hip_atomic_store(bw + i, 0u, __ATOMIC_RELAXED, __HIP_MEMORY_SCOPE_AGENT); }
+        if (F.bid == 0) { unsigned* bw = (unsigned*)F.ap->ws; for (int i = F.tid; i < CTL_WORDS; i += NTHR) __hip_atomic_store(bw + i, 0u, __ATOMIC_RELAXED, __HIP_MEMORY_SCOPE_AGENT); }
 #endif
         REPS(0) { p0_prologue(F); __syncthreads(); } }
 #if MK_N_LAUNCHES == 1
@@ -671,29 +735,11 @@
           pg8::gemm_phase<pg8::EpiPlain, pg8::StaticOrder, true, true>(F.lds, g, S, E, F.tid); }
     }
     SEAM(1);
-    if (IN(2)) REPS(2) {
-        PHASE_BEGIN(F);
-        int cur = -1;
-        for (int u = F.bid; u < 2048; u += F.G) { const int h = u & 7, c = u >> 3;
-            if (h != cur) { __syncthreads(); load_img(F.lds + IMG1, WSB(WS_WSM) + (size_t)h * 16384, F.tid); cur = h; }
-            gmlp_unit(F, c, h); }
-        PHASE_BEGIN(F);
-        cur = -1;
-        for (int u = F.bid; u < 2048; u += F.G) { const int h = u & 7, c = u >> 3;
-            if (h != cur) { __syncthreads(); load_img(F.lds + IMG1, WSB(WS_WA) + (size_t)h * 16384, F.tid); load_img(F.lds + IMG2, WSB(WS_WX) + (size_t)h * 16384, F.tid); cur = h; }
-            lru_unit<false>(F, c, h); }
-        __syncthreads();
+    if (IN(2)) {
+        REPS(2) { PHASE_BEGIN(F); gmlp_phase(F); }
+        REPS(4) { PHASE_BEGIN(F); lru_phase(F); }
     }
     SEAM(2);
-    if (IN(3)) REPS(3) {
-        PHASE_BEGIN(F);
-        int cur = -1;
-        for (int u = F.bid; u < 2048; u += F.G) { const int h = u & 7, c = u >> 3;
-            if (h != cur) { __syncthreads(); load_img(F.lds + IMG1, WSB(WS_WA) + (size_t)h * 16384, F.tid); load_img(F.lds + IMG2, WSB(WS_WX) + (size_t)h * 16384, F.tid); cur = h; }
-            lru_unit<true>(F, c, h); }
-        __syncthreads();
-    }
-    SEAM(3);
     if (IN(5)) REPS(5) {
         PHASE_BEGIN(F);
         pg8::StaticOrder S; S.init(M, DM, F.G, F.bid);
```
